# Performance work log

Measured on AMD Instinct MI355X. Metric: run time of the kernel, lower is better.

Reference implementation:

```python
"""Two-layer hybrid decoder trunk (YOCO-style dual path) with adaLN conditioning.

Layer 0 (self-decoder half): RMSNorm + adaLN -> Griffin RG-LRU recurrent block -> residual;
                             RMSNorm + adaLN -> SwiGLU FFN -> residual.
Shared K/V: RMSNorm + adaLN shift/scale of the stream after the last RG-LRU layer -> one K/V projection,
            blocked into 256-position blocks together with per-block key means (computed once).
Layer 1 (cross-decoder half): RMSNorm + adaLN -> MoBA block-sparse causal attention whose queries come
                             from this layer and whose keys/values/block means are the shared ones, with a
                             T5 relative-position bias -> residual; RMSNorm + adaLN -> SwiGLU FFN -> residual.
Final RMSNorm.

Inputs:  x (BATCH, SEQ, D_MODEL) float32, c (BATCH, D_MODEL) float32, plus parameters.
Output:  (BATCH, SEQ, D_MODEL).
"""
import math
import jax, jax.numpy as jnp
from jax import lax

D_MODEL = 1024
BATCH = 2
SEQ = 8192
DEPTH = 2

N_A_LAYERS = DEPTH // 2
N_B_LAYERS = DEPTH - N_A_LAYERS
LRU_WIDTH = 1280
LRU_BLOCK = 256
LRU_HEADS = LRU_WIDTH // LRU_BLOCK
CONV_WIDTH = 4
LRU_C = 8.0
N_HEADS = 8
N_KV_HEADS = 4
HEAD_DIM = 128
KV_GROUP = N_HEADS // N_KV_HEADS
MOBA_BLOCK = 256
MOBA_TOPK = 3
Q_CHUNK = 16
REL_BUCKETS = 32
REL_MAX_DIST = 128
D_FF = -(-8 * D_MODEL // (3 * 256)) * 256
RMS_EPS = 1e-6
NEG_INF = -1e30


def rmsnorm(x, g):
    xf = x.astype(jnp.float32)
    y = xf * lax.rsqrt(jnp.mean(xf * xf, axis=-1, keepdims=True) + RMS_EPS)
    return (y * g.astype(jnp.float32)).astype(x.dtype)


def modulate(h, shift, scale):
    return h * (1 + scale[:, None, :]) + shift[:, None, :]


def swiglu(h, w_gate, w_up, w_down):
    return (jax.nn.silu(h @ w_gate) * (h @ w_up)) @ w_down


def _lru_combine(left, right):
    a_l, b_l = left
    a_r, b_r = right
    return a_l * a_r, a_r * b_l + b_r


def rglru_mixer(h, w_in, conv_w, conv_b, w_gates, b_gates, lru_lambda, w_out):
    B, S, _ = h.shape
    u = h @ w_in
    y_br = jax.nn.gelu(u[..., :LRU_WIDTH])
    x_br = u[..., LRU_WIDTH:]
    xp = jnp.pad(x_br, ((0, 0), (CONV_WIDTH - 1, 0), (0, 0)))
    xc = sum(xp[:, k:k + S, :] * conv_w[k] for k in range(CONV_WIDTH)) + conv_b
    xb = xc.reshape(B, S, LRU_HEADS, LRU_BLOCK)
    g = jnp.einsum('bshi,hio->bsho', xb, w_gates)
    gr = g[..., :LRU_BLOCK].reshape(B, S, LRU_WIDTH) + b_gates[0]
    gi = g[..., LRU_BLOCK:].reshape(B, S, LRU_WIDTH) + b_gates[1]
    r = jax.nn.sigmoid(gr.astype(jnp.float32))
    i = jax.nn.sigmoid(gi.astype(jnp.float32))
    log_a = -LRU_C * r * jax.nn.softplus(-lru_lambda.astype(jnp.float32))
    a = jnp.exp(log_a)
    mult = jnp.sqrt(-jnp.expm1(2.0 * log_a))
    b = mult * (i * xc.astype(jnp.float32))
    _, hs = lax.associative_scan(_lru_combine, (a, b), axis=1)
    return (hs.astype(h.dtype) * y_br) @ w_out


def shared_kv(x, shift, scale, g, w_kv):
    B, S, _ = x.shape
    h = modulate(rmsnorm(x, g), shift, scale)
    kv = h @ w_kv
    nb = -(-S // MOBA_BLOCK)
    pad = nb * MOBA_BLOCK - S
    def blk(t):
        t = t.reshape(B, S, N_KV_HEADS, HEAD_DIM).transpose(0, 2, 1, 3)
        t = jnp.pad(t, ((0, 0), (0, 0), (0, pad), (0, 0)))
        return t.reshape(B, N_KV_HEADS, nb, MOBA_BLOCK, HEAD_DIM)
    k_blocks = blk(kv[..., :N_KV_HEADS * HEAD_DIM])
    v_blocks = blk(kv[..., N_KV_HEADS * HEAD_DIM:])
    k_mean = jnp.mean(k_blocks.astype(jnp.float32), axis=3)
    return k_blocks, v_blocks, k_mean


def t5_bucket(dist):
    dist = jnp.maximum(dist, 0)
    max_exact = REL_BUCKETS // 2
    d = jnp.maximum(dist, 1).astype(jnp.float32)
    large = max_exact + (jnp.log(d / max_exact) / math.log(REL_MAX_DIST / max_exact)
                         * (REL_BUCKETS - max_exact)).astype(jnp.int32)
    large = jnp.minimum(large, REL_BUCKETS - 1)
    return jnp.where(dist < max_exact, dist, large)


def moba_mixer(h, w_q, w_o, k_blocks, v_blocks, k_mean, rel_bias):
    B, S, _ = h.shape
    nb = k_blocks.shape[2]
    s_pad = nb * MOBA_BLOCK
    n_sel = min(MOBA_TOPK, nb)
    scale = HEAD_DIM ** -0.5
    q = (h @ w_q).reshape(B, S, N_HEADS, HEAD_DIM).transpose(0, 2, 1, 3)
    q = jnp.pad(q, ((0, 0), (0, 0), (0, s_pad - S), (0, 0)))
    kv_head = jnp.arange(N_HEADS) // KV_GROUP
    km = k_mean[:, kv_head]
    bi = jnp.arange(B)[:, None, None, None]
    kvh = kv_head[None, :, None, None]
    hi5 = jnp.arange(N_HEADS)[None, :, None, None, None]
    bias_tab = rel_bias.astype(jnp.float32)
    blk_pos = jnp.arange(MOBA_BLOCK)

    def chunk(ci):
        t0 = ci * Q_CHUNK
        qf = lax.dynamic_slice_in_dim(q, t0, Q_CHUNK, axis=2).astype(jnp.float32)
        pos = t0 + jnp.arange(Q_CHUNK)
        own = t0 // MOBA_BLOCK
        gate = jnp.einsum('bhcd,bhnd->bhcn', qf, km)
        gate = jnp.where(jnp.arange(nb) < own, gate, NEG_INF)
        _, idx = lax.top_k(gate, n_sel)
        sel_valid = jnp.arange(n_sel) < own
        ksel = k_blocks[bi, kvh, idx].astype(jnp.float32)
        vsel = v_blocks[bi, kvh, idx].astype(jnp.float32)
        s_sel = jnp.einsum('bhcd,bhcnkd->bhcnk', qf, ksel) * scale
        kpos_sel = idx[..., None] * MOBA_BLOCK + blk_pos
        dist_sel = pos[None, None, :, None, None] - kpos_sel
        s_sel = jnp.where(sel_valid[:, None], s_sel + bias_tab[hi5, t5_bucket(dist_sel)], NEG_INF)
        k_own = lax.dynamic_index_in_dim(k_blocks, own, axis=2, keepdims=False)[:, kv_head].astype(jnp.float32)
        v_own = lax.dynamic_index_in_dim(v_blocks, own, axis=2, keepdims=False)[:, kv_head].astype(jnp.float32)
        s_own = jnp.einsum('bhcd,bhkd->bhck', qf, k_own) * scale
        dist_own = pos[:, None] - (own * MOBA_BLOCK + blk_pos)[None, :]
        s_own = jnp.where(dist_own >= 0, s_own + bias_tab[:, t5_bucket(dist_own)], NEG_INF)
        logits = jnp.concatenate([s_sel.reshape(B, N_HEADS, Q_CHUNK, n_sel * MOBA_BLOCK), s_own], axis=-1)
        p = jax.nn.softmax(logits, axis=-1)
        p_sel = p[..., :n_sel * MOBA_BLOCK].reshape(B, N_HEADS, Q_CHUNK, n_sel, MOBA_BLOCK)
        p_own = p[..., n_sel * MOBA_BLOCK:]
        o = jnp.einsum('bhcnk,bhcnkd->bhcd', p_sel, vsel) + jnp.einsum('bhck,bhkd->bhcd', p_own, v_own)
        return o.astype(h.dtype)

    o = lax.map(chunk, jnp.arange(s_pad // Q_CHUNK))
    o = o.transpose(1, 0, 3, 2, 4).reshape(B, s_pad, N_HEADS * HEAD_DIM)[:, :S]
    return o @ w_o


def setup_inputs(seed: int = 0) -> dict:
    key = jax.random.key(seed)
    ks = jax.random.split(key, 32)
    nrm = lambda k, shape, s: jax.random.normal(k, shape, jnp.float32) * s
    D = D_MODEL
    u = jax.random.uniform(ks[10], (N_A_LAYERS, LRU_WIDTH), jnp.float32, 0.9, 0.999)
    a_base = u ** (1.0 / LRU_C)
    lru_lambda = jnp.log(a_base) - jnp.log1p(-a_base)
    return {
        "x": nrm(ks[0], (BATCH, SEQ, D), 1.0),
        "c": nrm(ks[1], (BATCH, D), 1.0),
        "mod_w": nrm(ks[2], (DEPTH, D, 6 * D), 0.5 * D ** -0.5),
        "mod_b": nrm(ks[3], (DEPTH, 6 * D), 0.02),
        "norm_mix": 1.0 + nrm(ks[4], (DEPTH, D), 0.02),
        "norm_ffn": 1.0 + nrm(ks[5], (DEPTH, D), 0.02),
        "lru_w_in": nrm(ks[6], (N_A_LAYERS, D, 2 * LRU_WIDTH), D ** -0.5),
        "lru_conv_w": nrm(ks[7], (N_A_LAYERS, CONV_WIDTH, LRU_WIDTH), CONV_WIDTH ** -0.5),
        "lru_conv_b": nrm(ks[8], (N_A_LAYERS, LRU_WIDTH), 0.02),
        "lru_w_gates": nrm(ks[9], (N_A_LAYERS, LRU_HEADS, LRU_BLOCK, 2 * LRU_BLOCK), LRU_BLOCK ** -0.5),
        "lru_b_gates": nrm(ks[11], (N_A_LAYERS, 2, LRU_WIDTH), 0.02),
        "lru_lambda": lru_lambda,
        "lru_w_out": nrm(ks[12], (N_A_LAYERS, LRU_WIDTH, D), LRU_WIDTH ** -0.5),
        "kv_mod_w": nrm(ks[13], (D, 2 * D), 0.5 * D ** -0.5),
        "kv_mod_b": nrm(ks[14], (2 * D,), 0.02),
        "kv_norm": 1.0 + nrm(ks[15], (D,), 0.02),
        "w_kv": nrm(ks[16], (D, 2 * N_KV_HEADS * HEAD_DIM), D ** -0.5),
        "attn_w_q": nrm(ks[17], (N_B_LAYERS, D, N_HEADS * HEAD_DIM), D ** -0.5),
        "attn_w_o": nrm(ks[18], (N_B_LAYERS, N_HEADS * HEAD_DIM, D), (N_HEADS * HEAD_DIM) ** -0.5),
        "rel_bias": nrm(ks[19], (N_HEADS, REL_BUCKETS), 0.2),
        "ffn_w_gate": nrm(ks[20], (DEPTH, D, D_FF), D ** -0.5),
        "ffn_w_up": nrm(ks[21], (DEPTH, D, D_FF), D ** -0.5),
        "ffn_w_down": nrm(ks[22], (DEPTH, D_FF, D), D_FF ** -0.5),
        "final_norm": 1.0 + nrm(ks[23], (D,), 0.02),
    }


def reference(x, c, mod_w, mod_b, norm_mix, norm_ffn, lru_w_in, lru_conv_w, lru_conv_b,
              lru_w_gates, lru_b_gates, lru_lambda, lru_w_out, kv_mod_w, kv_mod_b, kv_norm,
              w_kv, attn_w_q, attn_w_o, rel_bias, ffn_w_gate, ffn_w_up, ffn_w_down, final_norm):
    D = D_MODEL
    cs = jax.nn.silu(c)
    kv = None
    for l in range(DEPTH):
        if l == N_A_LAYERS:
            kv_mod = cs @ kv_mod_w + kv_mod_b
            kv = shared_kv(x, kv_mod[:, :D], kv_mod[:, D:], kv_norm, w_kv)
        mod = cs @ mod_w[l] + mod_b[l]
        sh_m, sc_m, g_m = mod[:, :D], mod[:, D:2 * D], mod[:, 2 * D:3 * D]
        sh_f, sc_f, g_f = mod[:, 3 * D:4 * D], mod[:, 4 * D:5 * D], mod[:, 5 * D:]
        h = modulate(rmsnorm(x, norm_mix[l]), sh_m, sc_m)
        if l < N_A_LAYERS:
            mix = rglru_mixer(h, lru_w_in[l], lru_conv_w[l], lru_conv_b[l], lru_w_gates[l],
                              lru_b_gates[l], lru_lambda[l], lru_w_out[l])
        else:
            j = l - N_A_LAYERS
            mix = moba_mixer(h, attn_w_q[j], attn_w_o[j], kv[0], kv[1], kv[2], rel_bias)
        x = x + g_m[:, None, :] * mix
        h = modulate(rmsnorm(x, norm_ffn[l]), sh_f, sc_f)
        x = x + g_f[:, None, :] * swiglu(h, ffn_w_gate[l], ffn_w_up[l], ffn_w_down[l])
    return rmsnorm(x, final_norm)
```

## Files before the change

### kernel.hip

```cpp
#include <hip/hip_runtime.h>
#include <cstdio>
#include <cstdint>
#include <cstddef>

#ifndef MK_N_LAUNCHES
#define MK_N_LAUNCHES 1
#endif

#define DRY_VARIANT 2
#define REPEAT_SET 0x0u
#define GAS __attribute__((address_space(1)))
#define LAS __attribute__((address_space(3)))
typedef unsigned short bf16;
typedef short bf16x8 __attribute__((ext_vector_type(8)));
typedef float f32x2 __attribute__((ext_vector_type(2)));
typedef float f32x4 __attribute__((ext_vector_type(4)));
typedef float f32x16 __attribute__((ext_vector_type(16)));
typedef unsigned u32x2 __attribute__((ext_vector_type(2)));
typedef unsigned u32x4 __attribute__((ext_vector_type(4)));
typedef __bf16 bf16x2_t __attribute__((ext_vector_type(2)));
typedef GAS unsigned gu32;

__device__ __forceinline__ unsigned pk2(float lo, float hi) { f32x2 v = {lo, hi}; return __builtin_bit_cast(unsigned, __builtin_convertvector(v, bf16x2_t)); }
__device__ __forceinline__ float bflo(unsigned u) { return __uint_as_float(u << 16); }
__device__ __forceinline__ float bfhi(unsigned u) { return __uint_as_float(u & 0xffff0000u); }
__device__ __forceinline__ void unpack8(const u32x4 v, float (&x)[8]) { x[0] = bflo(v.x); x[1] = bfhi(v.x); x[2] = bflo(v.y); x[3] = bfhi(v.y); x[4] = bflo(v.z); x[5] = bfhi(v.z); x[6] = bflo(v.w); x[7] = bfhi(v.w); }
__device__ __forceinline__ float fexp2(float x) { return __builtin_amdgcn_exp2f(x); }
__device__ __forceinline__ float frcp(float x) { return __builtin_amdgcn_rcpf(x); }
#define LOG2E 1.4426950408889634f

constexpr int BATCH = 2, SEQ = 8192, D = 1024, M = BATCH * SEQ;
constexpr int LW = 1280, LH = 5, LB = 256;
constexpr int FF = 2816;
constexpr int NH = 8, NKV = 4, HD = 128, BLK = 256, NB = SEQ / BLK;
constexpr float RMS_EPS = 1e-6f;

namespace pg8 {
constexpr int BM = 256, BK = 64, HALF = 128, HTB = HALF * BK * 2, STAGE_BYTES = 8 * HTB, NXCD = 8, WGM = 8;
__host__ __device__ __forceinline__ int lds_byte(int r, int c) { const int st = (r >> 4) * 2 + (c >> 5), rr = r & 15, cc = c & 31, ob = rr * 64 + cc * 2; return st * 1024 + (ob ^ (((ob >> 9) & 1) << 5)); }
__host__ __device__ __forceinline__ void stage_rc(int b, int& R, int& C) { const int st = b / 1024, sb = b % 1024, swz = sb ^ (((sb >> 9) & 1) << 5); R = (st >> 1) * 16 + swz / 64; C = (st & 1) * 32 + (swz % 64) / 2; }
__host__ __device__ __forceinline__ int perm32(int rho) { const int n = rho >> 4, i = rho & 15; return 8 * (i >> 2) + 4 * n + (i & 3); }

struct Unit { int pm, pn, acol; };
struct Gemm { const bf16* A; const bf16* Bt; int M, N, K, lda; };

struct StaticOrder {
    int nM, nN, nwg, G, c;
    __device__ void init(int M_, int N_, int G_, int c_) { nM = M_ / BM; nN = N_ / BM; nwg = nM * nN; G = G_; c = c_; }
    __device__ bool next(int i, Unit& u) const {
        const long L = (long)i * G + c; if (L >= nwg) return false;
        int wgid = (int)L; { const int q = nwg / NXCD, r = nwg % NXCD, xcd = wgid % NXCD, off = wgid / NXCD; wgid = (xcd < r ? xcd * (q + 1) : r * (q + 1) + (xcd - r) * q) + off; }
        const int nig = WGM * nN, gid = wgid / nig, fm = gid * WGM, gsz = (nM - fm) < WGM ? (nM - fm) : WGM;
        u.pm = fm + ((wgid % nig) % gsz); u.pn = (wgid % nig) / gsz; u.acol = 0; return true;
    }
};
struct GatesOrder {
    int G, c;
    __device__ bool next(int i, Unit& u) const { const int L = i * G + c; if (L >= 640) return false; u.pm = L / 10; u.pn = L - 10 * u.pm; u.acol = (u.pn >> 1) * 256; return true; }
};

template <class Epi, class Sched, bool ALIGN_EPI>
__device__ __forceinline__ void gemm_phase(LAS unsigned char* lds, const Gemm g, const Sched& S, const Epi& E) {
    int tid_ = threadIdx.x; asm volatile("" : "+v"(tid_));
    const int tid = tid_, wid = __builtin_amdgcn_readfirstlane(tid >> 6), lane = tid & 63, wr = wid >> 2, wc = wid & 3, fr = lane & 15, fq = lane >> 4;
    int K_ = g.K, lda_ = g.lda; asm volatile("" : "+s"(K_), "+s"(lda_));
    const int K = K_, nt = K / BK, lda = lda_;
    unsigned voffA[2], voffB[2];
#pragma unroll
    for (int i = 0; i < 2; ++i) { int R, C; stage_rc(tid * 16 + i * 8192, R, C); const int Rb = Epi::PERM ? ((R & ~31) + perm32(R & 31)) : R;
        voffA[i] = (unsigned)(R * lda + C) * 2u; voffB[i] = (unsigned)(Rb * K + C) * 2u; }
    const size_t kstep = (size_t)(BK * 2);
    const size_t hsA = (size_t)HALF * lda * 2, hsB = (size_t)HALF * K * 2;
    const size_t tsA = 2 * hsA, tsB = 2 * hsB;
    const unsigned ldsw = (unsigned)wid * 1024u;
    const int aoff = lds_byte(wr * 64 + fr, fq * 8), boff = lds_byte(wc * 32 + fr, fq * 8);
#define PG8_SA(b, h) (((b) * 2 + (h)) * HTB)
#define PG8_SB(b, h) ((4 + (b) * 2 + (h)) * HTB)
#define PG8_STAGE(bufoff, gbase, voff) do { _Pragma("unroll") for (int _i = 0; _i < 2; ++_i) \
        __builtin_amdgcn_global_load_lds((const unsigned*)((const char*)(gbase) + (voff)[_i]), (LAS unsigned*)(lds + (bufoff) + ldsw + _i * 8192), 16, 0, 0); } while (0)
#define PG8_LDA(dst, b, h) do { _Pragma("unroll") for (int m = 0; m < 4; ++m) _Pragma("unroll") for (int k = 0; k < 2; ++k) dst[m][k] = *(const LAS bf16x8*)(lds + PG8_SA(b, h) + aoff + m * 2048 + k * 1024); } while (0)
#define PG8_LDB(dst, b, h) do { _Pragma("unroll") for (int n = 0; n < 2; ++n) _Pragma("unroll") for (int k = 0; k < 2; ++k) dst[n][k] = *(const LAS bf16x8*)(lds + PG8_SB(b, h) + boff + n * 2048 + k * 1024); } while (0)
#define PG8_MMA(ai, bj, At, Bt) do { __builtin_amdgcn_s_setprio(1); _Pragma("unroll") for (int m = 0; m < 4; ++m) _Pragma("unroll") for (int n = 0; n < 2; ++n) _Pragma("unroll") for (int k = 0; k < 2; ++k) \
        acc[ai][bj][m][n] = __builtin_amdgcn_mfma_f32_16x16x32_bf16(Bt[n][k], At[m][k], acc[ai][bj][m][n], 0, 0, 0); __builtin_amdgcn_s_setprio(0); } while (0)
#define PG8_WAIT_V(n) asm volatile("s_waitcnt vmcnt(" #n ")" ::: "memory")
#define PG8_WAIT_L(n) asm volatile("s_waitcnt lgkmcnt(" #n ")" ::: "memory")
#define PG8_BAR __builtin_amdgcn_s_barrier()
#define PG8_SCHED __builtin_amdgcn_sched_barrier(0)
    Unit cur, nxt; int ui = 0;
    if (!S.next(0, cur)) return;
    f32x4 acc[2][2][4][2];
#pragma unroll
    for (int a = 0; a < 2; ++a)
#pragma unroll
        for (int b = 0; b < 2; ++b)
#pragma unroll
            for (int m = 0; m < 4; ++m)
#pragma unroll
                for (int n = 0; n < 2; ++n) acc[a][b][m][n] = (f32x4){0.f, 0.f, 0.f, 0.f};
    bf16x8 At[4][2], B0[2][2], B1[2][2];
    const char* cA = (const char*)g.A + (size_t)cur.pm * tsA + (size_t)cur.acol * 2; const char* cB = (const char*)g.Bt + (size_t)cur.pn * tsB;
    PG8_STAGE(PG8_SB(0, 0), cB, voffB); PG8_STAGE(PG8_SB(0, 1), cB + hsB, voffB); PG8_STAGE(PG8_SA(0, 0), cA, voffA); PG8_STAGE(PG8_SA(0, 1), cA + hsA, voffA);
    if (wr == 1) PG8_BAR;
    PG8_WAIT_V(2); PG8_BAR;
    PG8_STAGE(PG8_SB(1, 0), cB + kstep, voffB); PG8_STAGE(PG8_SA(1, 0), cA + kstep, voffA); PG8_STAGE(PG8_SB(1, 1), cB + hsB + kstep, voffB);
    PG8_WAIT_V(6); PG8_BAR;
    for (;;) {
        const bool has_next = S.next(ui + 1, nxt);
        const char* nA = has_next ? (const char*)g.A + (size_t)nxt.pm * tsA + (size_t)nxt.acol * 2 : cA; const char* nB = has_next ? (const char*)g.Bt + (size_t)nxt.pn * tsB : cB;
        for (int t = 0; t < nt; t += 2) {
            const bool last = (t == nt - 2);
            const char* a1 = cA + (size_t)(t + 1) * kstep;
            const char* a2 = last ? nA : cA + (size_t)(t + 2) * kstep; const char* b2 = last ? nB : cB + (size_t)(t + 2) * kstep;
            const char* a3 = a2 + kstep; const char* b3 = b2 + kstep;
            PG8_LDB(B0, 0, 0); PG8_LDB(B1, 0, 1); PG8_SCHED; PG8_LDA(At, 0, 0); PG8_STAGE(PG8_SA(1, 1), a1 + hsA, voffA);
            PG8_WAIT_V(8); PG8_WAIT_L(0); PG8_BAR; PG8_MMA(0, 0, At, B0); PG8_MMA(0, 1, At, B1); PG8_BAR; PG8_SCHED;
            PG8_LDA(At, 0, 1); PG8_STAGE(PG8_SB(0, 0), b2, voffB); PG8_STAGE(PG8_SB(0, 1), b2 + hsB, voffB); PG8_STAGE(PG8_SA(0, 0), a2, voffA);
            PG8_WAIT_V(8); PG8_WAIT_L(0); PG8_BAR; PG8_MMA(1, 0, At, B0); PG8_MMA(1, 1, At, B1); PG8_BAR; PG8_SCHED;
            PG8_LDB(B0, 1, 0); PG8_LDB(B1, 1, 1); PG8_SCHED; PG8_LDA(At, 1, 0); PG8_STAGE(PG8_SA(0, 1), a2 + hsA, voffA);
            PG8_WAIT_V(8); PG8_WAIT_L(0); PG8_BAR; PG8_MMA(0, 0, At, B0); PG8_MMA(0, 1, At, B1); PG8_BAR; PG8_SCHED;
            PG8_LDA(At, 1, 1); PG8_STAGE(PG8_SB(1, 0), b3, voffB); PG8_STAGE(PG8_SB(1, 1), b3 + hsB, voffB); PG8_STAGE(PG8_SA(1, 0), a3, voffA);
            PG8_WAIT_V(8); PG8_WAIT_L(0); PG8_BAR; PG8_MMA(1, 0, At, B0); PG8_MMA(1, 1, At, B1); PG8_BAR; PG8_SCHED;
        }
        if constexpr (ALIGN_EPI) { if (wr == 0) PG8_BAR; }
        E(acc, cur, wr, wc, fr, fq);
        if (!has_next) break;
#pragma unroll
        for (int a = 0; a < 2; ++a)
#pragma unroll
            for (int b = 0; b < 2; ++b)
#pragma unroll
                for (int m = 0; m < 4; ++m)
#pragma unroll
                    for (int n = 0; n < 2; ++n) acc[a][b][m][n] = (f32x4){0.f, 0.f, 0.f, 0.f};
        cur = nxt; cA = nA; cB = nB; ++ui;
        if constexpr (ALIGN_EPI) { if (wr == 1) PG8_BAR; }
    }
    PG8_WAIT_V(0);
    if constexpr (!ALIGN_EPI) { if (wr == 0) PG8_BAR; }
    PG8_BAR;
#undef PG8_SA
#undef PG8_SB
#undef PG8_STAGE
#undef PG8_LDA
#undef PG8_LDB
#undef PG8_MMA
#undef PG8_WAIT_V
#undef PG8_WAIT_L
#undef PG8_BAR
#undef PG8_SCHED
}

typedef f32x4 AccT[2][2][4][2];

struct EpiPlain {
    static constexpr bool PERM = true;
    bf16* O; int ldc; float scale;
    __device__ __forceinline__ void operator()(const AccT& acc, const Unit& u, int wr, int wc, int fr, int fq) const {
        const int row0 = u.pm * BM + wr * 64 + fr, col0 = u.pn * BM + wc * 32 + 8 * fq;
#pragma unroll
        for (int ai = 0; ai < 2; ++ai)
#pragma unroll
            for (int m = 0; m < 4; ++m) { bf16* rowp = O + (size_t)(row0 + ai * HALF + m * 16) * ldc + col0;
#pragma unroll
                for (int bj = 0; bj < 2; ++bj) { const f32x4 v0 = acc[ai][bj][m][0] * scale, v1 = acc[ai][bj][m][1] * scale;
                    u32x4 w; w.x = pk2(v0[0], v0[1]); w.y = pk2(v0[2], v0[3]); w.z = pk2(v1[0], v1[1]); w.w = pk2(v1[2], v1[3]);
                    *(u32x4*)(rowp + bj * HALF) = w; } }
    }
};
__device__ __forceinline__ float gelu_tanh(float v) {
    const float u2 = v * (1.5957691216057308f + 0.07135481627260025f * v * v);
    return v * frcp(1.0f + fexp2(-u2 * LOG2E));
}
struct EpiInProj {
    static constexpr bool PERM = true;
    bf16* Y; bf16* XB;
    __device__ __forceinline__ void operator()(const AccT& acc, const Unit& u, int wr, int wc, int fr, int fq) const {
        const int row0 = u.pm * BM + wr * 64 + fr; int colt = u.pn * BM; const bool isy = colt < LW; bf16* base = isy ? Y : XB; if (!isy) colt -= LW;
        const int col0 = colt + wc * 32 + 8 * fq;
#pragma unroll
        for (int ai = 0; ai < 2; ++ai)
#pragma unroll
            for (int m = 0; m < 4; ++m) { bf16* rowp = base + (size_t)(row0 + ai * HALF + m * 16) * LW + col0;
#pragma unroll
                for (int bj = 0; bj < 2; ++bj) { f32x4 v0 = acc[ai][bj][m][0], v1 = acc[ai][bj][m][1];
                    if (isy) {
#pragma unroll
                        for (int j = 0; j < 4; ++j) { v0[j] = gelu_tanh(v0[j]); v1[j] = gelu_tanh(v1[j]); } }
                    u32x4 w; w.x = pk2(v0[0], v0[1]); w.y = pk2(v0[2], v0[3]); w.z = pk2(v1[0], v1[1]); w.w = pk2(v1[2], v1[3]);
                    *(u32x4*)(rowp + bj * HALF) = w; } }
    }
};
struct EpiGates {
    static constexpr bool PERM = true;
    const bf16* XC; bf16* LA; bf16* BBo; const float* bgr; const float* bgi; const float* c8;
    __device__ __forceinline__ void operator()(const AccT& acc, const Unit& u, int wr, int wc, int fr, int fq) const {
        const int row0 = u.pm * BM + wr * 64 + fr; const int ch0 = (u.pn >> 1) * 256 + (u.pn & 1) * 128 + wc * 32 + 8 * fq;
        float br[8], bi[8], cc[8];
#pragma unroll
        for (int j = 0; j < 8; ++j) { br[j] = -LOG2E * bgr[ch0 + j]; bi[j] = -LOG2E * bgi[ch0 + j]; cc[j] = c8[ch0 + j]; }
#pragma unroll
        for (int ai = 0; ai < 2; ++ai)
#pragma unroll
            for (int m = 0; m < 4; ++m) { const size_t off = (size_t)(row0 + ai * HALF + m * 16) * LW + ch0;
                float xc[8]; unpack8(*(const u32x4*)(XC + off), xc);
                float la[8], bb[8];
#pragma unroll
                for (int n = 0; n < 2; ++n)
#pragma unroll
                    for (int j = 0; j < 4; ++j) { const int e = 4 * n + j;
                        const float r = frcp(1.0f + fexp2(acc[ai][0][m][n][j] * (-LOG2E) + br[e])), ig = frcp(1.0f + fexp2(acc[ai][1][m][n][j] * (-LOG2E) + bi[e]));
                        const float l = -cc[e] * r; const float a2 = fexp2((2.0f * LOG2E) * l);
                        la[e] = l; bb[e] = __builtin_sqrtf(1.0f - a2) * (ig * xc[e]); }
                u32x4 w; w.x = pk2(la[0], la[1]); w.y = pk2(la[2], la[3]); w.z = pk2(la[4], la[5]); w.w = pk2(la[6], la[7]);
                *(u32x4*)(LA + off) = w;
                w.x = pk2(bb[0], bb[1]); w.y = pk2(bb[2], bb[3]); w.z = pk2(bb[4], bb[5]); w.w = pk2(bb[6], bb[7]);
                *(u32x4*)(BBo + off) = w;
                asm volatile("" ::: "memory"); }
    }
};
struct EpiSwiGLU {
    static constexpr bool PERM = true;
    bf16* HF;
    __device__ __forceinline__ void operator()(const AccT& acc, const Unit& u, int wr, int wc, int fr, int fq) const {
        const int row0 = u.pm * BM + wr * 64 + fr, col0 = u.pn * HALF + wc * 32 + 8 * fq;
#pragma unroll
        for (int ai = 0; ai < 2; ++ai)
#pragma unroll
            for (int m = 0; m < 4; ++m) { float o[8];
#pragma unroll
                for (int n = 0; n < 2; ++n)
#pragma unroll
                    for (int j = 0; j < 4; ++j) { const float gt = acc[ai][0][m][n][j], up = acc[ai][1][m][n][j]; o[4 * n + j] = gt * frcp(1.0f + fexp2(-gt * LOG2E)) * up; }
                u32x4 w; w.x = pk2(o[0], o[1]); w.y = pk2(o[2], o[3]); w.z = pk2(o[4], o[5]); w.w = pk2(o[6], o[7]);
                *(u32x4*)(HF + (size_t)(row0 + ai * HALF + m * 16) * FF + col0) = w; }
    }
};
struct EpiResid {
    static constexpr bool PERM = true;
    const void* resid; void* out; const float* gv; int gstride; int rbf, obf;
    __device__ __forceinline__ void operator()(const AccT& acc, const Unit& u, int wr, int wc, int fr, int fq) const {
        const int row0 = u.pm * BM + wr * 64 + fr, col0 = u.pn * BM + wc * 32 + 8 * fq; const float* gp = gv + (size_t)(u.pm >> 5) * gstride + col0;
        f32x4 gg[2][2];
#pragma unroll
        for (int bj = 0; bj < 2; ++bj)
#pragma unroll
            for (int n = 0; n < 2; ++n) gg[bj][n] = *(const f32x4*)(gp + bj * HALF + 4 * n);
#pragma unroll
        for (int ai = 0; ai < 2; ++ai)
#pragma unroll
            for (int m = 0; m < 4; ++m) { const size_t off = (size_t)(row0 + ai * HALF + m * 16) * D + col0;
#pragma unroll
                for (int bj = 0; bj < 2; ++bj) { const size_t o = off + bj * HALF; f32x4 r0, r1;
                    if (rbf) { const u32x4 w = *(const u32x4*)((const bf16*)resid + o); r0 = (f32x4){bflo(w.x), bfhi(w.x), bflo(w.y), bfhi(w.y)}; r1 = (f32x4){bflo(w.z), bfhi(w.z), bflo(w.w), bfhi(w.w)}; }
                    else { r0 = __builtin_nontemporal_load((const f32x4*)((const float*)resid + o)); r1 = __builtin_nontemporal_load((const f32x4*)((const float*)resid + o + 4)); }
                    const f32x4 x0 = r0 + gg[bj][0] * acc[ai][bj][m][0], x1 = r1 + gg[bj][1] * acc[ai][bj][m][1];
                    if (obf) { u32x4 w; w.x = pk2(x0[0], x0[1]); w.y = pk2(x0[2], x0[3]); w.z = pk2(x1[0], x1[1]); w.w = pk2(x1[2], x1[3]); *(u32x4*)((bf16*)out + o) = w; }
                    else { *(f32x4*)((float*)out + o) = x0; *(f32x4*)((float*)out + o + 4) = x1; } } }
    }
};
}

constexpr size_t MiB = 1u << 20;
constexpr size_t WS_CTL = 0, CTL_ZERO_BYTES = 1 * MiB;
constexpr int CW_TMO = 0, CW_BAR = 4096, CW_LCNT = 16384;
constexpr size_t WS_MOD0 = 1 * MiB, WS_MOD1 = WS_MOD0 + 65536, WS_KVMOD = WS_MOD1 + 65536, WS_C8 = WS_KVMOD + 32768, WS_KM = WS_C8 + 8192;
constexpr size_t WS_SA = 250 * MiB, WS_SB = 253 * MiB;
constexpr size_t WS_ML = 5 * MiB;
constexpr size_t WS_WIN = 8 * MiB, WS_WG = 13 * MiB, WS_WOUT = 15 * MiB, WS_WKV = 18 * MiB, WS_WQ = 20 * MiB, WS_WO = 22 * MiB;
constexpr size_t WS_WGU0 = 24 * MiB, WS_WGU1 = 35 * MiB, WS_WD0 = 46 * MiB, WS_WD1 = 52 * MiB;
constexpr size_t ACT = 58 * MiB;
constexpr size_t WS_H_L0 = ACT, WS_Y = ACT + 32 * MiB, WS_XB = ACT + 72 * MiB, WS_XC = ACT + 112 * MiB, WS_BB = ACT + 152 * MiB;
constexpr size_t WS_H_F0 = ACT, WS_HF0 = ACT + 32 * MiB;
constexpr size_t WS_XS = 224 * MiB;
constexpr size_t DO_QB = 0, DO_KB = 32 * MiB, DO_VT = 48 * MiB;
constexpr size_t WS_LIST = ACT, WS_OP = ACT + 16 * MiB;
constexpr size_t WS_HKV = ACT + 16 * MiB, WS_H_L1 = ACT + 48 * MiB;
constexpr size_t WS_H_F1 = ACT + 112 * MiB, WS_HF1 = ACT;
constexpr size_t WS_END = 256 * MiB;
constexpr int LIST_CAP = 16384;

constexpr int RING_OFF = 0, RING_BYTES = 131072;
constexpr int LDSCTL_OFF = RING_BYTES, MISC_OFF = LDSCTL_OFF + 320;
constexpr int BT_OFF = LDSCTL_OFF + 512;
constexpr int PRE_OFF = BT_OFF + 4096;
constexpr int LDS_BYTES = 147456;
static_assert(PRE_OFF + 2048 <= LDS_BYTES, "LDS map");

#define RLX_AGENT __ATOMIC_RELAXED, __HIP_MEMORY_SCOPE_AGENT
#define LDS_WAIT() asm volatile("s_waitcnt lgkmcnt(0)" ::: "memory")

#define XB_TMO      128
#define XB_XCNT(j)  (256  + 64 * (j))
#define XB_XSUB(j)  (1280 + 64 * (j))
#define XB_XGEN(j)  (2304 + 64 * (j))
#define XB_TOP      3328
#define XB_TOPGEN   3392
#define XCD_BAR_WORDS 3456
#define XB_SPIN_CAP (1u << 18)
__device__ __forceinline__ unsigned xb_ld(unsigned* p)              { return __hip_atomic_load(p, __ATOMIC_RELAXED, __HIP_MEMORY_SCOPE_AGENT); }
__device__ __forceinline__ unsigned xb_add(unsigned* p, unsigned v) { return __hip_atomic_fetch_add(p, v, __ATOMIC_RELAXED, __HIP_MEMORY_SCOPE_AGENT); }
__device__ __forceinline__ unsigned xb_xcc_id() { return (unsigned)__builtin_amdgcn_s_getreg((3 << 11) | 20) & 0xFu; }
#define XB_SPIN(cond, bar) do { unsigned _sp = 0; while (cond) { __builtin_amdgcn_s_sleep(1); \
    if ((++_sp & 255u) == 0u) { if (xb_ld(&(bar)[XB_TMO])) break; if (_sp > XB_SPIN_CAP) { atomicAdd(&(bar)[XB_TMO], 1u); break; } } } } while (0)
struct XcdBarrier { unsigned* bar; unsigned x; volatile LAS unsigned* st; };
__device__ __forceinline__ XcdBarrier xcd_barrier_post(unsigned* bar, volatile LAS unsigned* st) {
    XcdBarrier b; b.bar = bar; b.x = xb_xcc_id(); b.st = st;
    if (threadIdx.x == 0) (void)xb_add(&bar[XB_XCNT(b.x)], 1u);
    return b;
}
__device__ __forceinline__ void xcd_barrier_complete(unsigned* bar, unsigned x, unsigned& nloc, unsigned& nx) {
    const unsigned G = gridDim.x * gridDim.y * gridDim.z;
    unsigned sum, cnt, mine, sp = 0u;
    for (;;) {
        sum = 0u; cnt = 0u; mine = 0u;
#pragma nounroll
        for (unsigned j = 0; j < 16; ++j) { const unsigned c = xb_ld(&bar[XB_XCNT(j)]); sum += c; cnt += (c > 0u) ? 1u : 0u; mine = (j == x) ? c : mine; }
        if (sum == G) break;
        __builtin_amdgcn_s_sleep(1);
        if ((++sp & 255u) == 0u) { if (xb_ld(&bar[XB_TMO])) break; if (sp > XB_SPIN_CAP) { atomicAdd(&bar[XB_TMO], 1u); break; } }
    }
    nloc = mine > 0u ? mine : 1u; nx = cnt > 0u ? cnt : 1u;
}
__device__ __forceinline__ void xcd_barrier(const XcdBarrier& b) {
    asm volatile("s_waitcnt vmcnt(0)" ::: "memory");
    __syncthreads();
    int tid0_ = threadIdx.x; asm volatile("" : "+v"(tid0_));
    if (tid0_ == 0) {
        unsigned* bar = b.bar;
        __builtin_amdgcn_s_waitcnt(0);
        unsigned nloc = b.st[0], nx = b.st[1];
        if (nloc == 0u) { xcd_barrier_complete(bar, b.x, nloc, nx); b.st[0] = nloc; b.st[1] = nx; }
        const unsigned old = xb_add(&bar[XB_XSUB(b.x)], 1u);
        const unsigned gen = old / nloc;
        if (old + 1u == (gen + 1u) * nloc) {
            __builtin_amdgcn_fence(__ATOMIC_RELEASE, "agent");
            asm volatile("s_waitcnt vmcnt(0)" ::: "memory");
            const unsigned og = xb_add(&bar[XB_TOP], 1u);
            const unsigned tg = og / nx;
            if (og + 1u == (tg + 1u) * nx) xb_add(&bar[XB_TOPGEN], 1u);
            else XB_SPIN(xb_ld(&bar[XB_TOPGEN]) == tg, bar);
            __builtin_amdgcn_fence(__ATOMIC_ACQUIRE, "agent");
            xb_add(&bar[XB_XGEN(b.x)], 1u);
            asm volatile("s_waitcnt vmcnt(0)" ::: "memory");
        } else {
            XB_SPIN(xb_ld(&bar[XB_XGEN(b.x)]) == gen, bar);
            __builtin_amdgcn_fence(__ATOMIC_ACQUIRE, "agent");
            asm volatile("s_waitcnt vmcnt(0)" ::: "memory");
        }
    }
    __syncthreads();
}

struct Args { const float* in[24]; float* out; unsigned char* ws; int ph_lo, ph_hi; };
static_assert(offsetof(Args, out) == 192 && offsetof(Args, ws) == 200, "kernarg layout");
struct Frame {
    LAS unsigned char* lds;
    int tid, lane, wave, G, bid, dry;
    const __attribute__((address_space(4))) unsigned char* kp; float* out; unsigned char* ws;
};
#define CAS __attribute__((address_space(4)))
#define ARG_IN(F, i) (((const float* const CAS*)(F).kp)[(i)])
enum { I_X = 0, I_C, I_MODW, I_MODB, I_NMIX, I_NFFN, I_WIN, I_CONVW, I_CONVB, I_WGATES, I_BGATES, I_LAMBDA, I_WOUT, I_KVMODW, I_KVMODB, I_KVNORM, I_WKV, I_WQ, I_WO, I_RELB, I_FGATE, I_FUP, I_FDOWN, I_FNORM };

__device__ __forceinline__ void fresh_ids(Frame& F) {
    int t = threadIdx.x; asm volatile("" : "+v"(t)); F.tid = t; F.lane = t & 63; F.wave = __builtin_amdgcn_readfirstlane(t >> 6);
    const CAS unsigned char* kp = (const CAS unsigned char*)__builtin_amdgcn_kernarg_segment_ptr(); asm volatile("" : "+s"(kp)); F.kp = kp;
    F.out = *(float* const CAS*)(kp + 192); F.ws = *(unsigned char* const CAS*)(kp + 200);
    int g = gridDim.x; asm volatile("" : "+s"(g)); F.G = g;
    int bx = blockIdx.x; asm volatile("" : "+s"(bx)); F.bid = bx;
}
__device__ __forceinline__ float wave_sum(float v) {
#pragma unroll
    for (int o = 1; o < 64; o <<= 1) v += __shfl_xor(v, o);
    return v;
}

__device__ __forceinline__ void p_modgemv(Frame& F) {
    LAS float* cs = (LAS float*)(F.lds + RING_OFF);
    LAS float* red = cs + 2048;
    for (int i = F.tid; i < 2048; i += 512) { const float c = ARG_IN(F, I_C)[i]; cs[i] = c * frcp(1.0f + fexp2(-c * LOG2E)); }
    __syncthreads();
    for (int it = F.bid; it < 224; it += F.G) {
        const float* W; const float* bias; float* out; int N, g;
        if (it < 96) { W = ARG_IN(F, I_MODW); N = 6 * D; g = it; bias = ARG_IN(F, I_MODB); out = (float*)(F.ws + WS_MOD0); }
        else if (it < 192) { W = ARG_IN(F, I_MODW) + (size_t)D * 6 * D; N = 6 * D; g = it - 96; bias = ARG_IN(F, I_MODB) + 6 * D; out = (float*)(F.ws + WS_MOD1); }
        else { W = ARG_IN(F, I_KVMODW); N = 2 * D; g = it - 192; bias = ARG_IN(F, I_KVMODB); out = (float*)(F.ws + WS_KVMOD); }
        const int col = g * 64 + F.lane; const int k0 = 128 * F.wave;
        const float* wp = W + (size_t)k0 * N + col;
        float a0 = 0.f, a1 = 0.f;
#pragma unroll 16
        for (int j = 0; j < 128; ++j) { const float w = __builtin_nontemporal_load(wp + (size_t)j * N); a0 += cs[k0 + j] * w; a1 += cs[1024 + k0 + j] * w; }
        red[(F.wave * 2 + 0) * 64 + F.lane] = a0; red[(F.wave * 2 + 1) * 64 + F.lane] = a1;
        __syncthreads();
        if (F.tid < 128) { const int b = F.tid >> 6, l = F.tid & 63; float s = 0.f;
#pragma unroll
            for (int w = 0; w < 8; ++w) s += red[(w * 2 + b) * 64 + l];
            out[(size_t)b * N + g * 64 + l] = s + bias[g * 64 + l]; }
        __syncthreads();
    }
}
struct TItem { const float* src; bf16* dst; int N, K, k0, n0, drow0; };
__device__ __forceinline__ void ti_load(const TItem& t, float (&wv)[32], int lane) {
#pragma unroll
    for (int i = 0; i < 32; ++i) wv[i] = __builtin_nontemporal_load(t.src + (size_t)(t.k0 + 2 * i + (lane >> 5)) * t.N + t.n0 + (lane & 31));
}
__device__ __forceinline__ void ti_store(const TItem& t, const float (&wv)[32], LAS float* scr, int lane) {
#pragma unroll
    for (int i = 0; i < 32; ++i) scr[(2 * i + (lane >> 5)) * 33 + (lane & 31)] = wv[i];
    LDS_WAIT(); asm volatile("" ::: "memory");
    const int c = lane & 7;
#pragma unroll
    for (int j = 0; j < 4; ++j) { const int n = (lane >> 3) + 8 * j; const LAS float* q = scr + (8 * c) * 33 + n;
        u32x4 o; o.x = pk2(q[0 * 33], q[1 * 33]); o.y = pk2(q[2 * 33], q[3 * 33]); o.z = pk2(q[4 * 33], q[5 * 33]); o.w = pk2(q[6 * 33], q[7 * 33]);
        *(GAS u32x4*)(t.dst + (size_t)(t.drow0 + n) * t.K + t.k0 + 8 * c) = o; }
    LDS_WAIT(); asm volatile("" ::: "memory");
}
__device__ __forceinline__ TItem ti_get(Frame& F, int stage, int r) {
    unsigned char* ws = F.ws; TItem t;
    constexpr int I_IN = (D / 64) * (2 * LW / 32), I_G = LH * (LB / 64) * (2 * LB / 32), I_SQ = (D / 64) * (D / 32), I_FU = (D / 64) * (FF / 32);
    if (stage == 0) {
        if (r < I_IN) { const int nb = 2 * LW / 32; t = TItem{ARG_IN(F, I_WIN), (bf16*)(ws + WS_WIN), 2 * LW, D, 64 * (r / nb), 32 * (r % nb), 32 * (r % nb)}; return t; } r -= I_IN;
        if (r < I_G) { const int h = r / 64, rr = r % 64, n0 = 32 * (rr % 16);
            t = TItem{ARG_IN(F, I_WGATES) + (size_t)h * LB * 2 * LB, (bf16*)(ws + WS_WG), 2 * LB, LB, 64 * (rr / 16), n0, (2 * h + ((n0 % 256) / 128)) * 256 + 128 * (n0 / 256) + (n0 % 128)}; return t; } r -= I_G;
        { const int nb = D / 32; t = TItem{ARG_IN(F, I_WOUT), (bf16*)(ws + WS_WOUT), D, LW, 64 * (r / nb), 32 * (r % nb), 32 * (r % nb)}; return t; }
    }
    const int l = stage - 1;
    if (stage == 2) {
        if (r < 3 * I_SQ) { const int w = r / I_SQ, rr = r % I_SQ, nb = D / 32;
            t = TItem{w == 0 ? ARG_IN(F, I_WKV) : (w == 1 ? ARG_IN(F, I_WQ) : ARG_IN(F, I_WO)), (bf16*)(ws + (w == 0 ? WS_WKV : (w == 1 ? WS_WQ : WS_WO))), D, D, 64 * (rr / nb), 32 * (rr % nb), 32 * (rr % nb)}; return t; } r -= 3 * I_SQ;
    }
    if (r < 2 * I_FU) { const int up = r / I_FU, rr = r % I_FU, nb = FF / 32, n0 = 32 * (rr % nb);
        t = TItem{(up ? ARG_IN(F, I_FUP) : ARG_IN(F, I_FGATE)) + (size_t)l * D * FF, (bf16*)(ws + (l ? WS_WGU1 : WS_WGU0)), FF, D, 64 * (rr / nb), n0, 256 * (n0 / 128) + 128 * up + (n0 % 128)}; return t; } r -= 2 * I_FU;
    { const int nb = D / 32; t = TItem{ARG_IN(F, I_FDOWN) + (size_t)l * FF * D, (bf16*)(ws + (l ? WS_WD1 : WS_WD0)), D, FF, 64 * (r / nb), 32 * (r % nb), 32 * (r % nb)}; return t; }
}
__device__ __forceinline__ void p_weights(Frame& F, int stage, int gw, int NGW) {
    LAS float* scr = (LAS float*)(F.lds + RING_OFF + 16384 + F.wave * 12288);
    constexpr int I_IN = (D / 64) * (2 * LW / 32), I_G = LH * (LB / 64) * (2 * LB / 32), I_OUT = (LW / 64) * (D / 32), I_SQ = (D / 64) * (D / 32), I_FU = (D / 64) * (FF / 32), I_FD = (FF / 64) * (D / 32);
    const int nitems = stage == 0 ? I_IN + I_G + I_OUT : (stage == 1 ? 2 * I_FU + I_FD : 3 * I_SQ + 2 * I_FU + I_FD);
    if (stage == 0)
        for (int i = F.bid * 512 + F.tid; i < LW; i += F.G * 512) { const float x = -ARG_IN(F, I_LAMBDA)[i]; const float sp = fmaxf(x, 0.f) + log1pf(__expf(-fabsf(x))); ((float*)(F.ws + WS_C8))[i] = 8.0f * sp; }
    int it = gw; if (it >= nitems) return;
    float va[32], vb[32];
    TItem ta = ti_get(F, stage, it), tb = ta; ti_load(ta, va, F.lane);
    for (;;) {
        const int it2 = it + NGW; const bool m2 = it2 < nitems;
        if (m2) { tb = ti_get(F, stage, it2); ti_load(tb, vb, F.lane); }
        ti_store(ta, va, scr, F.lane);
        if (!m2) break;
        const int it3 = it2 + NGW; const bool m3 = it3 < nitems;
        if (m3) { ta = ti_get(F, stage, it3); ti_load(ta, va, F.lane); }
        ti_store(tb, vb, scr, F.lane);
        if (!m3) break;
        it = it3;
    }
}
__device__ __forceinline__ void p_weights_bubble(Frame& F, int stage) {
    const int G = F.G, rounds = (640 + G - 1) / G, full = 640 - (rounds - 1) * G;
    if (F.dry) return;
    if (full < G) { if (F.bid >= full) p_weights(F, stage, (F.bid - full) * 8 + F.wave, (G - full) * 8); }
    else p_weights(F, stage, F.bid * 8 + F.wave, G * 8);
}
template <int NOUT, bool XBF>
__device__ __forceinline__ void norm_mod_rows(Frame& F, const void* X, const float* g0, const float* sh0, const float* sc0, int bs0, bf16* o0,
                                              const float* g1, const float* sh1, const float* sc1, int bs1, bf16* o1) {
    const int gw = F.bid * 8 + F.wave, NGW = F.G * 8;
    for (int b = 0; b < BATCH; ++b) {
        f32x4 gs0[4], sv0[4], gs1[4], sv1[4];
#pragma unroll
        for (int j = 0; j < 4; ++j) { const int c = 8 * (F.lane + 64 * (j >> 1)) + 4 * (j & 1);
            const f32x4 g = *(const f32x4*)(g0 + c), sc = *(const f32x4*)(sc0 + (size_t)b * bs0 + c); gs0[j] = g * (sc + 1.0f); sv0[j] = *(const f32x4*)(sh0 + (size_t)b * bs0 + c);
            if (NOUT == 2) { const f32x4 gB = *(const f32x4*)(g1 + c), scB = *(const f32x4*)(sc1 + (size_t)b * bs1 + c); gs1[j] = gB * (scB + 1.0f); sv1[j] = *(const f32x4*)(sh1 + (size_t)b * bs1 + c); } }
        u32x4 rawb[2]; f32x4 rawf[4];
        auto load_row = [&](int m) {
            if constexpr (XBF) { const u32x4* xr = (const u32x4*)((const bf16*)X + (size_t)m * D) + F.lane; rawb[0] = xr[0]; rawb[1] = xr[64]; }
            else { const f32x4* xr = (const f32x4*)((const float*)X + (size_t)m * D) + 2 * F.lane; rawf[0] = __builtin_nontemporal_load(xr); rawf[1] = __builtin_nontemporal_load(xr + 1); rawf[2] = __builtin_nontemporal_load(xr + 128); rawf[3] = __builtin_nontemporal_load(xr + 129); } };
        int m = b * SEQ + gw; const int mend = (b + 1) * SEQ;
        if (m < mend) load_row(m);
        for (; m < mend; m += NGW) {
            f32x4 v[4]; float s = 0.f;
            if constexpr (XBF) {
#pragma unroll
                for (int jj = 0; jj < 2; ++jj) { const u32x4 w = rawb[jj]; v[2 * jj] = (f32x4){bflo(w.x), bfhi(w.x), bflo(w.y), bfhi(w.y)}; v[2 * jj + 1] = (f32x4){bflo(w.z), bfhi(w.z), bflo(w.w), bfhi(w.w)}; }
            } else {
#pragma unroll
                for (int j = 0; j < 4; ++j) v[j] = rawf[j]; }
            if (m + NGW < mend) load_row(m + NGW);
#pragma unroll
            for (int j = 0; j < 4; ++j) s += (v[j].x * v[j].x + v[j].y * v[j].y) + (v[j].z * v[j].z + v[j].w * v[j].w);
            const float rstd = 1.0f / sqrtf(wave_sum(s) * (1.0f / D) + RMS_EPS);
            u32x4* p0 = (u32x4*)(o0 + (size_t)m * D) + F.lane;
#pragma unroll
            for (int jj = 0; jj < 2; ++jj) { const f32x4 y0 = v[2 * jj] * rstd * gs0[2 * jj] + sv0[2 * jj], y1 = v[2 * jj + 1] * rstd * gs0[2 * jj + 1] + sv0[2 * jj + 1];
                u32x4 w; w.x = pk2(y0.x, y0.y); w.y = pk2(y0.z, y0.w); w.z = pk2(y1.x, y1.y); w.w = pk2(y1.z, y1.w); p0[64 * jj] = w; }
            if (NOUT == 2) { u32x4* p1 = (u32x4*)(o1 + (size_t)m * D) + F.lane;
#pragma unroll
                for (int jj = 0; jj < 2; ++jj) { const f32x4 y0 = v[2 * jj] * rstd * gs1[2 * jj] + sv1[2 * jj], y1 = v[2 * jj + 1] * rstd * gs1[2 * jj + 1] + sv1[2 * jj + 1];
                    u32x4 w; w.x = pk2(y0.x, y0.y); w.y = pk2(y0.z, y0.w); w.z = pk2(y1.x, y1.y); w.w = pk2(y1.z, y1.w); p1[64 * jj] = w; } }
        }
    }
}
__device__ __forceinline__ void final_norm_rows(Frame& F, const float* X, float* O, const float* g) {
    const int gw = F.bid * 8 + F.wave, NGW = F.G * 8;
    f32x4 gg[4];
#pragma unroll
    for (int j = 0; j < 4; ++j) gg[j] = *(const f32x4*)(g + 4 * (F.lane + 64 * j));
    f32x4 nx[4];
    int m = gw;
    if (m < M) { const f32x4* xr = (const f32x4*)(X + (size_t)m * D) + F.lane;
#pragma unroll
        for (int j = 0; j < 4; ++j) nx[j] = xr[64 * j]; }
    for (; m < M; m += NGW) {
        f32x4 v[4]; float s = 0.f;
#pragma unroll
        for (int j = 0; j < 4; ++j) v[j] = nx[j];
        if (m + NGW < M) { const f32x4* xr = (const f32x4*)(X + (size_t)(m + NGW) * D) + F.lane;
#pragma unroll
            for (int j = 0; j < 4; ++j) nx[j] = xr[64 * j]; }
#pragma unroll
        for (int j = 0; j < 4; ++j) s += (v[j].x * v[j].x + v[j].y * v[j].y) + (v[j].z * v[j].z + v[j].w * v[j].w);
        const float rstd = 1.0f / sqrtf(wave_sum(s) * (1.0f / D) + RMS_EPS);
        f32x4* orow = (f32x4*)(O + (size_t)m * D) + F.lane;
#pragma unroll
        for (int j = 0; j < 4; ++j) __builtin_nontemporal_store(v[j] * rstd * gg[j], orow + 64 * j);
    }
}

__device__ __forceinline__ void p_conv(Frame& F) {
    const bf16* XB = (const bf16*)(F.ws + WS_XB); bf16* XC = (bf16*)(F.ws + WS_XC);
    const float* cw = ARG_IN(F, I_CONVW); const float* cb = ARG_IN(F, I_CONVB);
    const int NT = F.G * 512;
    for (int gid = F.bid * 512 + F.tid; gid < (M / 32) * (LW / 8); gid += NT) {
        const int cg = gid % (LW / 8), chunk = gid / (LW / 8), ch = cg * 8, m0 = chunk * 32;
        float w0[8], w1[8], w2[8], w3[8], bb[8];
#pragma unroll
        for (int e = 0; e < 8; ++e) { w0[e] = cw[ch + e]; w1[e] = cw[LW + ch + e]; w2[e] = cw[2 * LW + ch + e]; w3[e] = cw[3 * LW + ch + e]; bb[e] = cb[ch + e]; }
        float x3[8], x2[8], x1[8], x0[8];
        if ((m0 % SEQ) == 0) {
#pragma unroll
            for (int e = 0; e < 8; ++e) { x3[e] = 0.f; x2[e] = 0.f; x1[e] = 0.f; }
        } else {
            unpack8(*(const u32x4*)(XB + (size_t)(m0 - 3) * LW + ch), x3); unpack8(*(const u32x4*)(XB + (size_t)(m0 - 2) * LW + ch), x2); unpack8(*(const u32x4*)(XB + (size_t)(m0 - 1) * LW + ch), x1);
        }
#pragma unroll 4
        for (int r = 0; r < 32; ++r) {
            unpack8(*(const u32x4*)(XB + (size_t)(m0 + r) * LW + ch), x0);
            float o[8];
#pragma unroll
            for (int e = 0; e < 8; ++e) { o[e] = bb[e] + w0[e] * x3[e] + w1[e] * x2[e] + w2[e] * x1[e] + w3[e] * x0[e]; x3[e] = x2[e]; x2[e] = x1[e]; x1[e] = x0[e]; }
            u32x4 w; w.x = pk2(o[0], o[1]); w.y = pk2(o[2], o[3]); w.z = pk2(o[4], o[5]); w.w = pk2(o[6], o[7]);
            *(u32x4*)(XC + (size_t)(m0 + r) * LW + ch) = w;
        }
    }
}
constexpr int SCH = 32, NCH = SEQ / SCH, CG = LW / 8;
__device__ __forceinline__ void p_scan1(Frame& F) {
    const u32x4* LA = (const u32x4*)(F.ws + WS_XB); const u32x4* BB = (const u32x4*)(F.ws + WS_BB);
    float* SA = (float*)(F.ws + WS_SA); float* SB = (float*)(F.ws + WS_SB);
    const int NT = F.G * 512;
    for (int gid = F.bid * 512 + F.tid; gid < BATCH * NCH * CG; gid += NT) {
        const int g = gid % CG, bc = gid / CG;
        const u32x4* la = LA + (size_t)bc * SCH * CG + g; const u32x4* bb = BB + (size_t)bc * SCH * CG + g;
        float h[8], sm[8];
#pragma unroll
        for (int e = 0; e < 8; ++e) { h[e] = 0.f; sm[e] = 0.f; }
#pragma unroll 1
        for (int r0 = 0; r0 < SCH; r0 += 16) {
            u32x4 lv[16], bv[16];
#pragma unroll
            for (int r = 0; r < 16; ++r) { lv[r] = la[(size_t)(r0 + r) * CG]; bv[r] = bb[(size_t)(r0 + r) * CG]; }
#pragma unroll
            for (int r = 0; r < 16; ++r) { float l[8], u[8]; unpack8(lv[r], l); unpack8(bv[r], u);
#pragma unroll
                for (int e = 0; e < 8; ++e) { h[e] = fexp2(l[e] * LOG2E) * h[e] + u[e]; sm[e] += l[e]; } }
        }
        f32x4* sa = (f32x4*)(SA + (size_t)bc * LW + 8 * g); f32x4* sb = (f32x4*)(SB + (size_t)bc * LW + 8 * g);
        sa[0] = (f32x4){fexp2(sm[0] * LOG2E), fexp2(sm[1] * LOG2E), fexp2(sm[2] * LOG2E), fexp2(sm[3] * LOG2E)};
        sa[1] = (f32x4){fexp2(sm[4] * LOG2E), fexp2(sm[5] * LOG2E), fexp2(sm[6] * LOG2E), fexp2(sm[7] * LOG2E)};
        sb[0] = (f32x4){h[0], h[1], h[2], h[3]}; sb[1] = (f32x4){h[4], h[5], h[6], h[7]};
    }
}
__device__ __forceinline__ void p_scan_carry(Frame& F) {
    const float* SA = (const float*)(F.ws + WS_SA); float* SB = (float*)(F.ws + WS_SB);
    LAS float* segA = (LAS float*)(F.lds + RING_OFF); LAS float* segB = segA + 512;
    const int seg = F.tid >> 5, cl = F.tid & 31;
    for (int it = F.bid; it < BATCH * (LW / 32); it += F.G) {
        const int b = it / (LW / 32), ch = (it % (LW / 32)) * 32 + cl;
        const size_t base = (size_t)(b * NCH + 16 * seg) * LW + ch;
        float a[16], bq[16];
#pragma unroll
        for (int j = 0; j < 16; ++j) { a[j] = SA[base + (size_t)j * LW]; bq[j] = SB[base + (size_t)j * LW]; }
        float A = 1.f, B = 0.f;
#pragma unroll
        for (int j = 0; j < 16; ++j) { B = a[j] * B + bq[j]; A *= a[j]; }
        segA[seg * 32 + cl] = A; segB[seg * 32 + cl] = B;
        __syncthreads();
        float H = 0.f;
        for (int s2 = 0; s2 < seg; ++s2) H = segA[s2 * 32 + cl] * H + segB[s2 * 32 + cl];
#pragma unroll
        for (int j = 0; j < 16; ++j) { SB[base + (size_t)j * LW] = H; H = a[j] * H + bq[j]; }
        __syncthreads();
    }
}
__device__ __forceinline__ void p_scan2(Frame& F) {
    const u32x4* LA = (const u32x4*)(F.ws + WS_XB); const u32x4* BB = (const u32x4*)(F.ws + WS_BB);
    u32x4* Y = (u32x4*)(F.ws + WS_Y); u32x4* YO = F.dry ? (u32x4*)(F.ws + WS_XC) : Y;
    const float* SB = (const float*)(F.ws + WS_SB);
    const int NT = F.G * 512;
    for (int gid = F.bid * 512 + F.tid; gid < BATCH * NCH * CG; gid += NT) {
        const int g = gid % CG, bc = gid / CG;
        const size_t base = (size_t)bc * SCH * CG + g;
        float h[8];
        { const f32x4 c0 = *(const f32x4*)(SB + (size_t)bc * LW + 8 * g), c1 = *(const f32x4*)(SB + (size_t)bc * LW + 8 * g + 4);
          h[0] = c0.x; h[1] = c0.y; h[2] = c0.z; h[3] = c0.w; h[4] = c1.x; h[5] = c1.y; h[6] = c1.z; h[7] = c1.w; }
#pragma unroll 1
        for (int r0 = 0; r0 < SCH; r0 += 8) {
            u32x4 lv[8], bv[8], yv[8];
#pragma unroll
            for (int r = 0; r < 8; ++r) { const size_t o = base + (size_t)(r0 + r) * CG; lv[r] = LA[o]; bv[r] = BB[o]; yv[r] = Y[o]; }
#pragma unroll
            for (int r = 0; r < 8; ++r) { float l[8], u[8], y[8]; unpack8(lv[r], l); unpack8(bv[r], u); unpack8(yv[r], y);
#pragma unroll
                for (int e = 0; e < 8; ++e) h[e] = fexp2(l[e] * LOG2E) * h[e] + u[e];
                u32x4 w; w.x = pk2(h[0] * y[0], h[1] * y[1]); w.y = pk2(h[2] * y[2], h[3] * y[3]); w.z = pk2(h[4] * y[4], h[5] * y[5]); w.w = pk2(h[6] * y[6], h[7] * y[7]);
                YO[base + (size_t)(r0 + r) * CG] = w; }
        }
    }
}

__device__ __forceinline__ void p_kmean(Frame& F) {
    if (F.dry && DRY_VARIANT == 5) return;
    const bf16* KB = (const bf16*)((unsigned char*)F.out + DO_KB); float* KM = (float*)(F.ws + WS_KM);
    LAS float* red = (LAS float*)(F.lds + RING_OFF);
    const int dg = F.lane & 15, rg = F.wave * 4 + (F.lane >> 4);
    for (int it = F.bid; it < BATCH * NKV * NB; it += F.G) {
        const int n = it % NB, kvh = (it / NB) % NKV, b = it / (NB * NKV);
        const u32x4* kp = (const u32x4*)(KB + (size_t)(b * SEQ + n * BLK + rg * 8) * (NKV * HD) + kvh * HD) + dg;
        float sm[8];
#pragma unroll
        for (int e = 0; e < 8; ++e) sm[e] = 0.f;
        u32x4 kv[8];
#pragma unroll
        for (int r = 0; r < 8; ++r) kv[r] = kp[(size_t)r * (NKV * HD / 8)];
#pragma unroll
        for (int r = 0; r < 8; ++r) { float x[8]; unpack8(kv[r], x);
#pragma unroll
            for (int e = 0; e < 8; ++e) sm[e] += x[e]; }
#pragma unroll
        for (int e = 0; e < 8; ++e) red[rg * 128 + 8 * dg + e] = sm[e];
        __syncthreads();
        if (F.tid < 128) { float t = 0.f;
#pragma unroll
            for (int w = 0; w < 32; ++w) t += red[w * 128 + F.tid];
            KM[(size_t)it * HD + F.tid] = t * (1.0f / BLK); }
        __syncthreads();
    }
}
#define MFMA32(a, b, c) __builtin_amdgcn_mfma_f32_32x32x16_bf16((a), (b), (c), 0, 0, 0)
__device__ __forceinline__ void top3_insert(float g, int n, float& v0, float& v1, float& v2, int& i0, int& i1, int& i2) {
    const bool c0 = g > v0, c1 = g > v1, c2 = g > v2;
    const float nv2 = c1 ? v1 : (c2 ? g : v2); const int ni2 = c1 ? i1 : (c2 ? n : i2);
    const float nv1 = c0 ? v0 : (c1 ? g : v1); const int ni1 = c0 ? i0 : (c1 ? n : i1);
    v0 = c0 ? g : v0; i0 = c0 ? n : i0; v1 = nv1; i1 = ni1; v2 = nv2; i2 = ni2;
}
__device__ __forceinline__ void gate_group(const bf16* QB, const bf16x8 (&kh)[8], const bf16x8 (&kl)[8], LAS int* cntl, int b, int tg, int h, int kvh, int li, int hi, int own,
                                           int& s0, int& s1, int& s2, int& p0, int& p1, int& p2) {
    const int t = tg + li;
    const bf16* qp = QB + (size_t)(b * SEQ + t) * D + h * HD + 8 * hi;
    f32x16 acc;
#pragma unroll
    for (int r = 0; r < 16; ++r) acc[r] = 0.f;
#pragma unroll
    for (int ks = 0; ks < 8; ++ks) { const bf16x8 qf = *(const bf16x8*)(qp + 16 * ks); acc = MFMA32(kh[ks], qf, acc); acc = MFMA32(kl[ks], qf, acc); }
    int i0 = -1, i1 = -1, i2 = -1; float v0 = -3.0e38f, v1 = -3.0e38f, v2 = -3.0e38f;
#pragma unroll
    for (int r = 0; r < 16; ++r) { const int n = (r & 3) + 8 * (r >> 2) + 4 * hi; top3_insert(n < own ? acc[r] : -3.0e38f, n, v0, v1, v2, i0, i1, i2); }
    const float w0 = __shfl_xor(v0, 32), w1 = __shfl_xor(v1, 32), w2 = __shfl_xor(v2, 32);
    const int j0 = __shfl_xor(i0, 32), j1 = __shfl_xor(i1, 32), j2 = __shfl_xor(i2, 32);
    top3_insert(j0 >= 0 ? w0 : -3.0e38f, j0, v0, v1, v2, i0, i1, i2);
    top3_insert(j1 >= 0 ? w1 : -3.0e38f, j1, v0, v1, v2, i0, i1, i2);
    top3_insert(j2 >= 0 ? w2 : -3.0e38f, j2, v0, v1, v2, i0, i1, i2);
    s0 = i0; s1 = i1; s2 = i2; p0 = 0; p1 = 0; p2 = 0;
    if (hi == 0) {
        if (i0 >= 0) p0 = __hip_atomic_fetch_add(&cntl[kvh * NB + i0], 1, __ATOMIC_RELAXED, __HIP_MEMORY_SCOPE_WORKGROUP);
        if (i1 >= 0) p1 = __hip_atomic_fetch_add(&cntl[kvh * NB + i1], 1, __ATOMIC_RELAXED, __HIP_MEMORY_SCOPE_WORKGROUP);
        if (i2 >= 0) p2 = __hip_atomic_fetch_add(&cntl[kvh * NB + i2], 1, __ATOMIC_RELAXED, __HIP_MEMORY_SCOPE_WORKGROUP);
    }
}
__device__ __forceinline__ void p_gate(Frame& F) {
    const bf16* QB = (const bf16*)((unsigned char*)F.out + DO_QB); const float* KM = (const float*)(F.ws + WS_KM);
    unsigned* LIST = (unsigned*)(F.ws + (F.dry ? WS_OP : WS_LIST)); unsigned* gcnt = (unsigned*)(F.ws + WS_CTL) + CW_LCNT + (F.dry ? 256 : 0);
    LAS int* cntl = (LAS int*)(F.lds + RING_OFF);
    const int h = F.wave, kvh = h >> 1, li = F.lane & 31, hi = F.lane >> 5;
    for (int tile = F.bid; tile < M / 64; tile += F.G) {
        const int b = tile / (SEQ / 64), t0 = (tile % (SEQ / 64)) * 64, own = t0 / BLK;
        if (F.tid < 256) cntl[F.tid] = 0;
        __syncthreads();
        bf16x8 kh[8], kl[8];
        { const float* kmp = KM + ((size_t)((b * NKV + kvh) * NB + li)) * HD + 8 * hi;
#pragma unroll
          for (int ks = 0; ks < 8; ++ks) { const f32x4 a = *(const f32x4*)(kmp + 16 * ks), c = *(const f32x4*)(kmp + 16 * ks + 4);
              u32x4 wh; wh.x = pk2(a.x, a.y); wh.y = pk2(a.z, a.w); wh.z = pk2(c.x, c.y); wh.w = pk2(c.z, c.w);
              u32x4 wl; wl.x = pk2(a.x - bflo(wh.x), a.y - bfhi(wh.x)); wl.y = pk2(a.z - bflo(wh.y), a.w - bfhi(wh.y)); wl.z = pk2(c.x - bflo(wh.z), c.y - bfhi(wh.z)); wl.w = pk2(c.z - bflo(wh.w), c.w - bfhi(wh.w));
              kh[ks] = __builtin_bit_cast(bf16x8, wh); kl[ks] = __builtin_bit_cast(bf16x8, wl); } }
        int sa0, sa1, sa2, pa0, pa1, pa2, sb0, sb1, sb2, pb0, pb1, pb2;
        gate_group(QB, kh, kl, cntl, b, t0, h, kvh, li, hi, own, sa0, sa1, sa2, pa0, pa1, pa2);
        gate_group(QB, kh, kl, cntl, b, t0 + 32, h, kvh, li, hi, own, sb0, sb1, sb2, pb0, pb1, pb2);
        __syncthreads();
        if (F.tid < 128) { const int c = cntl[F.tid]; int base = 0; if (c > 0) base = (int)atomicAdd(&gcnt[b * 128 + F.tid], (unsigned)c); cntl[128 + F.tid] = base; }
        __syncthreads();
        if (hi == 0) {
            const size_t lb = (size_t)(b * 128 + kvh * NB); const int cb = 128 + kvh * NB;
            const unsigned ea = ((unsigned)(t0 + li) << 3) | ((unsigned)(h & 1) << 2), eb = ((unsigned)(t0 + 32 + li) << 3) | ((unsigned)(h & 1) << 2);
            if (sa0 >= 0) LIST[(lb + sa0) * LIST_CAP + cntl[cb + sa0] + pa0] = ea | 0u;
            if (sa1 >= 0) LIST[(lb + sa1) * LIST_CAP + cntl[cb + sa1] + pa1] = ea | 1u;
            if (sa2 >= 0) LIST[(lb + sa2) * LIST_CAP + cntl[cb + sa2] + pa2] = ea | 2u;
            if (sb0 >= 0) LIST[(lb + sb0) * LIST_CAP + cntl[cb + sb0] + pb0] = eb | 0u;
            if (sb1 >= 0) LIST[(lb + sb1) * LIST_CAP + cntl[cb + sb1] + pb1] = eb | 1u;
            if (sb2 >= 0) LIST[(lb + sb2) * LIST_CAP + cntl[cb + sb2] + pb2] = eb | 2u;
        }
        __syncthreads();
    }
}

constexpr int HBUF = 65536;
__device__ __forceinline__ void build_bias_table(Frame& F) {
    LAS float* BT = (LAS float*)(F.lds + BT_OFF);
    for (int i = F.tid; i < NH * 128; i += 512) { const int h = i >> 7, d = i & 127; int bk;
        if (d < 16) bk = d; else { bk = 16 + (int)(logf((float)d / 16.0f) / 2.0794415416798357f * 16.0f); bk = bk < 31 ? bk : 31; }
        BT[i] = ARG_IN(F, I_RELB)[h * 32 + bk] * LOG2E; }
}
__device__ __forceinline__ void glds_half(Frame& F, int b, int kvh, int n, int half, int buf) {
    int ln = F.lane; asm volatile("" : "+v"(ln));
    const int wv = F.wave;
    const char* kb = (const char*)((const bf16*)((unsigned char*)F.out + DO_KB) + (size_t)(b * SEQ + n * BLK + half * 128 + 16 * wv) * (NKV * HD) + kvh * HD);
    const char* vb = (const char*)((const bf16*)((unsigned char*)F.out + DO_VT) + (size_t)(kvh * HD + 16 * wv) * M + b * SEQ + n * BLK + half * 128);
    const int r4 = ln >> 4, slot = ln & 15;
#pragma unroll
    for (int i = 0; i < 4; ++i) { const int rr = 4 * i + r4; const unsigned ko = (unsigned)(rr * (NKV * HD) * 2 + ((slot ^ rr) << 4));
        __builtin_amdgcn_global_load_lds((const unsigned*)(kb + ko), (LAS unsigned*)(F.lds + RING_OFF + buf * HBUF + (wv * 4 + i) * 1024), 16, 0, 0); }
#pragma unroll
    for (int i = 0; i < 4; ++i) { const int rr = 4 * i + r4; const unsigned vo = (unsigned)rr * (unsigned)(M * 2) + (unsigned)((slot ^ rr) << 4);
        __builtin_amdgcn_global_load_lds((const unsigned*)(vb + vo), (LAS unsigned*)(F.lds + RING_OFF + buf * HBUF + 32768 + (wv * 4 + i) * 1024), 16, 0, 0); }
}
#define ATT_WAIT_BAR() do { asm volatile("s_waitcnt vmcnt(0) lgkmcnt(0)" ::: "memory"); __builtin_amdgcn_s_barrier(); asm volatile("" ::: "memory"); } while (0)
struct AttState { f32x16 o[4]; float m, l; };
template <int MODE>
__device__ __forceinline__ void attn_tile(Frame& F, AttState& st, const bf16x8 (&qf)[8], const int kbase, const int vbase, int kt, int qpos, int hbase, float cb) {
    const int hi = F.lane >> 5;
    const LAS float* BT = (const LAS float*)(F.lds + BT_OFF) + hbase;
    const LAS unsigned char* hb = F.lds + RING_OFF + (kt >> 1) * HBUF;
    const int kl = kt & 1;
    f32x16 s[2];
#pragma unroll
    for (int sub = 0; sub < 2; ++sub) {
        f32x16 a;
#pragma unroll
        for (int r = 0; r < 16; ++r) a[r] = 0.f;
#pragma unroll
        for (int ks = 0; ks < 8; ++ks) { const bf16x8 kf = *(const LAS bf16x8*)(hb + (kbase ^ (ks << 5)) + (64 * kl + 32 * sub) * 256); a = MFMA32(kf, qf[ks], a); }
        s[sub] = a;
    }
    float mx = -1.0e30f;
#pragma unroll
    for (int sub = 0; sub < 2; ++sub)
#pragma unroll
        for (int r = 0; r < 16; ++r) { const int key = 64 * kt + 32 * sub + (r & 7) + 8 * hi + 16 * (r >> 3);
            float v = s[sub][r];
            if (MODE == 0) v += cb;
            else { const int dist = qpos - key; const int idx = dist < 0 ? 0 : (dist > 127 ? 127 : dist); v += BT[idx]; if (MODE == 2 && dist < 0) v = -1.0e30f; }
            s[sub][r] = v; mx = fmaxf(mx, v); }
    mx = fmaxf(mx, __shfl_xor(mx, 32));
    if (__any(mx > st.m)) {
        const float mnew = fmaxf(st.m, mx), alpha = fexp2(st.m - mnew);
        st.m = mnew; st.l *= alpha;
#pragma unroll
        for (int db = 0; db < 4; ++db) st.o[db] = st.o[db] * alpha;
    }
    const float mcur = st.m;
    float ls = 0.f;
#pragma unroll
    for (int sub = 0; sub < 2; ++sub) {
        bf16x8 pf[2];
#pragma unroll
        for (int sh = 0; sh < 2; ++sh) { float p[8];
#pragma unroll
            for (int j = 0; j < 8; ++j) { p[j] = fexp2(s[sub][8 * sh + j] - mcur); ls += p[j]; }
            u32x4 w; w.x = pk2(p[0], p[1]); w.y = pk2(p[2], p[3]); w.z = pk2(p[4], p[5]); w.w = pk2(p[6], p[7]);
            pf[sh] = __builtin_bit_cast(bf16x8, w); }
#pragma unroll
        for (int db = 0; db < 4; ++db)
#pragma unroll
            for (int sh = 0; sh < 2; ++sh) { const bf16x8 vf = *(const LAS bf16x8*)(hb + 32768 + (vbase ^ ((kl * 4 + sub * 2 + sh) << 5)) + db * 32 * 256);
                st.o[db] = MFMA32(vf, pf[sh], st.o[db]); }
    }
    st.l += ls;
}
__device__ __forceinline__ void attn_lane_offsets(int lane, int& kbase, int& vbase) {
    const int i = lane & 31, hi = lane >> 5;
    const int pi = (i & ~12) | ((i & 8) >> 1) | ((i & 4) << 1);
    kbase = pi * 256 + (((hi ^ pi) & 15) << 4);
    vbase = i * 256 + (((hi ^ i) & 15) << 4);
}
__device__ __forceinline__ void attn_init(AttState& st) {
#pragma unroll
    for (int db = 0; db < 4; ++db)
#pragma unroll
        for (int r = 0; r < 16; ++r) st.o[db][r] = 0.f;
    st.m = -1.0e30f; st.l = 0.f;
}
__device__ __forceinline__ void store_row16(const f32x16 (&o)[4], float scale, bf16* rowp, int hi) {
#pragma unroll
    for (int db = 0; db < 4; ++db)
#pragma unroll
        for (int g = 0; g < 4; g += 2) {
            unsigned a0 = pk2(o[db][4 * g] * scale, o[db][4 * g + 1] * scale), a1 = pk2(o[db][4 * g + 2] * scale, o[db][4 * g + 3] * scale);
            unsigned b0 = pk2(o[db][4 * g + 4] * scale, o[db][4 * g + 5] * scale), b1 = pk2(o[db][4 * g + 6] * scale, o[db][4 * g + 7] * scale);
            const auto r0 = __builtin_amdgcn_permlane32_swap(a0, b0, false, false); const auto r1 = __builtin_amdgcn_permlane32_swap(a1, b1, false, false);
            u32x4 w; w.x = r0[0]; w.y = r1[0]; w.z = r0[1]; w.w = r1[1];
            *(u32x4*)(rowp + 32 * db + 8 * (g + hi)) = w; }
}
__device__ __forceinline__ void addrow16(f32x16 (&o)[4], float cs, const bf16* rowp, int hi) {
#pragma unroll
    for (int db = 0; db < 4; ++db)
#pragma unroll
        for (int g = 0; g < 4; g += 2) {
            const u32x4 w = *(const u32x4*)(rowp + 32 * db + 8 * (g + hi));
            const auto r0 = __builtin_amdgcn_permlane32_swap(w.x, w.z, false, false); const auto r1 = __builtin_amdgcn_permlane32_swap(w.y, w.w, false, false);
            o[db][4 * g] += cs * bflo(r0[0]); o[db][4 * g + 1] += cs * bfhi(r0[0]); o[db][4 * g + 2] += cs * bflo(r1[0]); o[db][4 * g + 3] += cs * bfhi(r1[0]);
            o[db][4 * g + 4] += cs * bflo(r0[1]); o[db][4 * g + 5] += cs * bfhi(r0[1]); o[db][4 * g + 6] += cs * bflo(r1[1]); o[db][4 * g + 7] += cs * bfhi(r1[1]); }
}
__device__ __forceinline__ unsigned pk4_fp8(float a, float b, float c, float d) { unsigned w = 0; w = __builtin_amdgcn_cvt_pk_fp8_f32(a, b, w, false); w = __builtin_amdgcn_cvt_pk_fp8_f32(c, d, w, true); return w; }
__device__ __forceinline__ void store_row_fp8(const f32x16 (&o)[4], float scale, unsigned char* rowp, int hi) {
#pragma unroll
    for (int db = 0; db < 4; ++db) {
        unsigned W[4];
#pragma unroll
        for (int g = 0; g < 4; ++g) W[g] = pk4_fp8(o[db][4 * g] * scale, o[db][4 * g + 1] * scale, o[db][4 * g + 2] * scale, o[db][4 * g + 3] * scale);
        const auto r0 = __builtin_amdgcn_permlane32_swap(W[0], W[2], false, false);
        const auto r1 = __builtin_amdgcn_permlane32_swap(W[1], W[3], false, false);
        u32x4 w; w.x = r0[0]; w.y = r0[1]; w.z = r1[0]; w.w = r1[1];
        *(u32x4*)(rowp + 32 * db + 16 * hi) = w; }
}
__device__ __forceinline__ void addrow_fp8(f32x16 (&o)[4], float cs, const unsigned char* rowp, int hi) {
#pragma unroll
    for (int db = 0; db < 4; ++db) {
        const u32x4 x = *(const u32x4*)(rowp + 32 * db + 16 * hi);
        const auto r0 = __builtin_amdgcn_permlane32_swap(x.x, x.y, false, false);
        const auto r1 = __builtin_amdgcn_permlane32_swap(x.z, x.w, false, false);
        const unsigned G[4] = {r0[0], r1[0], r0[1], r1[1]};
#pragma unroll
        for (int g = 0; g < 4; ++g) { o[db][4 * g] += cs * __builtin_amdgcn_cvt_f32_fp8(G[g], 0); o[db][4 * g + 1] += cs * __builtin_amdgcn_cvt_f32_fp8(G[g], 1);
            o[db][4 * g + 2] += cs * __builtin_amdgcn_cvt_f32_fp8(G[g], 2); o[db][4 * g + 3] += cs * __builtin_amdgcn_cvt_f32_fp8(G[g], 3); } }
}
__device__ __forceinline__ int find_list(const LAS int* pre, int item) {
    int lo = 0, hi = 256;
#pragma unroll
    for (int it = 0; it < 8; ++it) { const int mid = (lo + hi) >> 1; if (pre[mid] <= item) lo = mid; else hi = mid; }
    return __builtin_amdgcn_readfirstlane(lo);
}

__device__ __forceinline__ void p_attn_sparse(Frame& F) {
    const bf16* QB = (const bf16*)((unsigned char*)F.out + DO_QB); const unsigned* LIST = (const unsigned*)(F.ws + WS_LIST);
    unsigned* gcnt = (unsigned*)(F.ws + WS_CTL) + CW_LCNT;
    bf16* OP = (bf16*)(F.ws + WS_OP); f32x2* ML = (f32x2*)(F.ws + WS_ML);
    LAS int* pre = (LAS int*)(F.lds + PRE_OFF);
    LAS int* cnts = pre + 264;
    build_bias_table(F);
    if (F.tid < 256) { const int c = (int)__hip_atomic_load(gcnt + F.tid, RLX_AGENT); cnts[F.tid] = c; pre[F.tid + 1] = (c + 255) >> 8; }
    __syncthreads();
    if (F.tid == 0) { int s = 0; pre[0] = 0; for (int i = 1; i <= 256; ++i) { s += pre[i]; pre[i] = s; } }
    __syncthreads();
    const int total = (F.dry && DRY_VARIANT == 3) ? 0 : pre[256];
    int kbase, vbase; attn_lane_offsets(F.lane, kbase, vbase);
    const int hi = F.lane >> 5;
    int item = F.bid;
    int l = 0;
    unsigned ent = 0; bf16x8 qf[8]; bool valid = false;
#define SPARSE_FETCH_ENT(l_, item_) do { const int chunk_ = (item_) - pre[l_]; const int cnt_ = cnts[l_]; const int ri_ = chunk_ * 256 + F.wave * 32 + (F.lane & 31); \
        ent = LIST[(size_t)(l_) * LIST_CAP + (ri_ < cnt_ ? ri_ : cnt_ - 1)]; } while (0)
#define SPARSE_FETCH_Q(l_) do { const int t_ = (int)(ent >> 3), h_ = 2 * (((l_) >> 5) & 3) + (int)((ent >> 2) & 1u); const unsigned mrow_ = (unsigned)(((l_) >> 7) * SEQ + t_); \
        _Pragma("unroll") for (int ks = 0; ks < 8; ++ks) qf[ks] = *(const bf16x8*)(QB + (mrow_ * D + h_ * HD + 16 * ks + 8 * hi)); } while (0)
    if (item < total) { l = find_list(pre, item); glds_half(F, l >> 7, (l >> 5) & 3, l & 31, 0, 0); SPARSE_FETCH_ENT(l, item); SPARSE_FETCH_Q(l); ATT_WAIT_BAR(); }
    while (item < total) {
        const int b = l >> 7, kvh = (l >> 5) & 3, n = l & 31;
        const int t = (int)(ent >> 3), h = 2 * kvh + (int)((ent >> 2) & 1u), slot = (int)(ent & 3u);
        const unsigned mrow = (unsigned)(b * SEQ + t);
        glds_half(F, b, kvh, n, 1, 1);
        AttState st; attn_init(st);
        const int qpos = t - n * BLK;
        const LAS float* BT = (const LAS float*)(F.lds + BT_OFF);
        const float cb = BT[h * 128 + 127];
        const bool far = __all(qpos - 255 >= 127);
        if (far) {
#pragma unroll 1
            for (int kt = 0; kt < 2; ++kt) attn_tile<0>(F, st, qf, kbase, vbase, kt, qpos, h * 128, cb);
        } else {
#pragma unroll 1
            for (int kt = 0; kt < 2; ++kt) attn_tile<1>(F, st, qf, kbase, vbase, kt, qpos, h * 128, cb);
        }
        ATT_WAIT_BAR();
        const int item2 = item + F.G; int l2 = 0; const bool more = item2 < total;
        if (more) { l2 = find_list(pre, item2); glds_half(F, l2 >> 7, (l2 >> 5) & 3, l2 & 31, 0, 0); SPARSE_FETCH_ENT(l2, item2); }
        if (far) {
#pragma unroll 1
            for (int kt = 2; kt < 4; ++kt) attn_tile<0>(F, st, qf, kbase, vbase, kt, qpos, h * 128, cb);
        } else {
#pragma unroll 1
            for (int kt = 2; kt < 4; ++kt) attn_tile<1>(F, st, qf, kbase, vbase, kt, qpos, h * 128, cb);
        }
        if (more) { SPARSE_FETCH_Q(l2); }
        asm volatile("s_waitcnt vmcnt(8)" ::: "memory");
        __builtin_amdgcn_s_barrier(); asm volatile("" ::: "memory");
        const float lt = st.l + __shfl_xor(st.l, 32); const float inv = 1.0f / lt;
        {
            const unsigned prow = (mrow * NH + h) * 3 + slot;
            store_row_fp8(st.o, inv, (unsigned char*)OP + (size_t)prow * HD, hi);
            if (hi == 0) ML[prow] = (f32x2){st.m, lt};
        }
        item = item2; l = l2;
    }
#undef SPARSE_FETCH_ENT
#undef SPARSE_FETCH_Q
    ATT_WAIT_BAR();
}
__device__ __forceinline__ void p_attn_own(Frame& F) {
    const bf16* QB = (const bf16*)((unsigned char*)F.out + DO_QB); bf16* OB = (bf16*)((unsigned char*)F.out + DO_QB);
    const bf16* OP = (const bf16*)(F.ws + WS_OP); const f32x2* ML = (const f32x2*)(F.ws + WS_ML);
    build_bias_table(F);
    int kbase, vbase; attn_lane_offsets(F.lane, kbase, vbase);
    const int hi = F.lane >> 5;
    for (int item = F.bid; item < BATCH * NKV * NB; item += F.G) {
        const int kvh = item % NKV, j = (item / NKV) % NB, b = item / (NKV * NB);
        glds_half(F, b, kvh, j, 0, 0); glds_half(F, b, kvh, j, 1, 1);
        ATT_WAIT_BAR();
#pragma unroll 1
        for (int task = 0; task < 2; ++task) {
            const int h = 2 * kvh + task, qg = task ? 7 - F.wave : F.wave;
            const int qpos = qg * 32 + (F.lane & 31), t = j * BLK + qpos;
            const unsigned mrow = (unsigned)(b * SEQ + t);
            bf16x8 qf[8];
#pragma unroll
            for (int ks = 0; ks < 8; ++ks) qf[ks] = *(const bf16x8*)(QB + (mrow * D + h * HD + 16 * ks + 8 * hi));
            AttState st; attn_init(st);
            const int ntile = (qg >> 1) + 1;
#pragma unroll 1
            for (int kt = 0; kt < ntile; ++kt) attn_tile<2>(F, st, qf, kbase, vbase, kt, qpos, h * 128, 0.f);
            const float lo = st.l + __shfl_xor(st.l, 32);
            const int nvalid = j < 3 ? j : 3;
            const unsigned prow = (mrow * NH + h) * 3;
            f32x2 ml[3]; float mxx = st.m;
#pragma unroll
            for (int s = 0; s < 3; ++s) { ml[s] = (f32x2){-1.0e30f, 0.f}; if (s < nvalid) { ml[s] = ML[prow + s]; mxx = fmaxf(mxx, ml[s].x); } }
            const float co = fexp2(st.m - mxx); float den = co * lo;
#pragma unroll
            for (int db = 0; db < 4; ++db) st.o[db] = st.o[db] * co;
#pragma unroll
            for (int s = 0; s < 3; ++s) if (s < nvalid) { const float cs = ml[s].y * fexp2(ml[s].x - mxx); den += cs;
                addrow_fp8(st.o, cs, (const unsigned char*)OP + (size_t)(prow + s) * HD, hi); }
            const float inv = 1.0f / den;
            bf16* ob = F.dry ? (bf16*)(F.ws + WS_LIST) + ((mrow & 8191u) * D + h * HD) : OB + (mrow * D + h * HD);
            store_row16(st.o, inv, ob, hi);
        }
        ATT_WAIT_BAR();
    }
}

__global__ void __launch_bounds__(512, 2) yoco_fwd(Args args) {
    extern __shared__ __attribute__((aligned(16))) unsigned char lds_raw[];
    Frame F;
    F.lds = (LAS unsigned char*)lds_raw;
    F.tid = threadIdx.x; F.lane = F.tid & 63; F.wave = __builtin_amdgcn_readfirstlane(F.tid >> 6); F.G = gridDim.x;
    F.out = args.out; F.ws = args.ws; F.kp = (const CAS unsigned char*)__builtin_amdgcn_kernarg_segment_ptr();
    unsigned char* ws = args.ws;
    for (int u = F.tid; u < (LDS_BYTES - LDSCTL_OFF) / 4; u += 512) ((LAS unsigned*)(F.lds + LDSCTL_OFF))[u] = 0u;
    __syncthreads();
    volatile LAS unsigned* MISC = (volatile LAS unsigned*)(F.lds + MISC_OFF);
    XcdBarrier bar; bar.bar = (unsigned*)(ws + WS_CTL) + CW_BAR; bar.x = 0; bar.st = nullptr;
    const int lo = args.ph_lo, hi = args.ph_hi;
    if (hi - lo > 1) bar = xcd_barrier_post((unsigned*)(ws + WS_CTL) + CW_BAR, MISC + 8);
#ifndef PHASE_MASK
#define PHASE_MASK 0xffffffffu
#endif
#define EN(k) (((PHASE_MASK) >> (k)) & 1u)
    for (int pid = lo; pid < hi; ++pid) {
      const int nrep = 1 + (int)((REPEAT_SET >> pid) & 1u);
      for (int rep = 0; rep < nrep; ++rep) {
        fresh_ids(F); ws = F.ws; F.dry = rep;
        const int cid = F.bid;
        float* MOD0 = (float*)(ws + WS_MOD0); float* MOD1 = (float*)(ws + WS_MOD1); float* KVMOD = (float*)(ws + WS_KVMOD);
        switch (pid) {
        case 0: if (EN(0)) { p_modgemv(F); } break;
        case 1: if (EN(1)) { p_weights(F, 0, F.bid * 8 + F.wave, F.G * 8); norm_mod_rows<1, false>(F, ARG_IN(F, I_X), ARG_IN(F, I_NMIX), MOD0, MOD0 + D, 6 * D, (bf16*)(ws + WS_H_L0), nullptr, nullptr, nullptr, 0, nullptr); } break;
        case 2: if (EN(2)) { pg8::Gemm g{(const bf16*)(ws + WS_H_L0), (const bf16*)(ws + WS_WIN), M, 2 * LW, D, D}; pg8::StaticOrder S; S.init(M, 2 * LW, F.G, cid);
                pg8::EpiInProj E{(bf16*)(ws + WS_Y), (bf16*)(ws + WS_XB)};
                pg8::gemm_phase<pg8::EpiInProj, pg8::StaticOrder, true>(F.lds + RING_OFF, g, S, E); p_weights_bubble(F, 1); } break;
        case 3: if (EN(3)) p_conv(F); break;
        case 4: if (EN(4)) { pg8::Gemm g{(const bf16*)(ws + WS_XC), (const bf16*)(ws + WS_WG), M, 2 * LW, LB, LW}; pg8::GatesOrder S{F.G, cid};
                pg8::EpiGates E{(const bf16*)(ws + WS_XC), (bf16*)(ws + WS_XB), (bf16*)(ws + WS_BB), ARG_IN(F, I_BGATES), ARG_IN(F, I_BGATES) + LW, (const float*)(ws + WS_C8)};
                pg8::gemm_phase<pg8::EpiGates, pg8::GatesOrder, true>(F.lds + RING_OFF, g, S, E); p_weights_bubble(F, 2); } break;
        case 5: if (EN(5)) p_scan1(F); break;
        case 6: if (EN(6)) p_scan_carry(F); break;
        case 7: if (EN(6)) p_scan2(F); break;
        case 8: case 18: if (EN(7)) { const int layer = pid == 18; float* MOD = layer ? MOD1 : MOD0;
                pg8::Gemm g; pg8::EpiResid E; pg8::StaticOrder S; S.init(M, D, F.G, cid);
                if (layer == 0) { g = pg8::Gemm{(const bf16*)(ws + WS_Y), (const bf16*)(ws + WS_WOUT), M, D, LW, LW}; E = pg8::EpiResid{ARG_IN(F, I_X), ws + WS_XS, MOD + 2 * D, 6 * D, 0, 1}; }
                else { g = pg8::Gemm{(const bf16*)((unsigned char*)F.out + DO_QB), (const bf16*)(ws + WS_WO), M, D, D, D}; E = pg8::EpiResid{ws + WS_XS, ws + WS_XS, MOD + 2 * D, 6 * D, 1, 1}; }
                pg8::gemm_phase<pg8::EpiResid, pg8::StaticOrder, true>(F.lds + RING_OFF, g, S, E); } break;
        case 9: case 19: if (EN(8)) { const int layer = pid == 19; float* MOD = layer ? MOD1 : MOD0;
                norm_mod_rows<1, true>(F, ws + WS_XS, ARG_IN(F, I_NFFN) + layer * D, MOD + 3 * D, MOD + 4 * D, 6 * D, (bf16*)(ws + (layer ? WS_H_F1 : WS_H_F0)), nullptr, nullptr, nullptr, 0, nullptr); } break;
        case 10: case 20: if (EN(9)) { const int layer = pid == 20;
                pg8::Gemm g{(const bf16*)(ws + (layer ? WS_H_F1 : WS_H_F0)), (const bf16*)(ws + (layer ? WS_WGU1 : WS_WGU0)), M, 2 * FF, D, D}; pg8::StaticOrder S; S.init(M, 2 * FF, F.G, cid);
                pg8::EpiSwiGLU E{(bf16*)(ws + (layer ? WS_HF1 : WS_HF0))};
                pg8::gemm_phase<pg8::EpiSwiGLU, pg8::StaticOrder, true>(F.lds + RING_OFF, g, S, E); } break;
        case 11: case 21: if (EN(10)) { const int layer = pid == 21; float* MOD = layer ? MOD1 : MOD0;
                pg8::Gemm g{(const bf16*)(ws + (layer ? WS_HF1 : WS_HF0)), (const bf16*)(ws + (layer ? WS_WD1 : WS_WD0)), M, D, FF, FF}; pg8::StaticOrder S; S.init(M, D, F.G, cid);
                pg8::EpiResid E{ws + WS_XS, layer ? (void*)F.out : (void*)(ws + WS_XS), MOD + 5 * D, 6 * D, 1, layer ? 0 : 1};
                pg8::gemm_phase<pg8::EpiResid, pg8::StaticOrder, true>(F.lds + RING_OFF, g, S, E); } break;
        case 12: if (EN(11)) norm_mod_rows<2, true>(F, ws + WS_XS, ARG_IN(F, I_KVNORM), KVMOD, KVMOD + D, 2 * D, (bf16*)(ws + WS_HKV), ARG_IN(F, I_NMIX) + D, MOD1, MOD1 + D, 6 * D, (bf16*)(ws + WS_H_L1)); break;
        case 13: if (EN(12)) {
                for (int g3 = 0; g3 < 3; ++g3) {
                    pg8::Gemm g; pg8::EpiPlain E; pg8::StaticOrder S;
                    if (g3 == 0) { g = pg8::Gemm{(const bf16*)(ws + WS_HKV), (const bf16*)(ws + WS_WKV), M, NKV * HD, D, D}; E = pg8::EpiPlain{(bf16*)((unsigned char*)F.out + DO_KB), NKV * HD, 1.0f}; S.init(M, NKV * HD, F.G, cid); }
                    else if (g3 == 1) { g = pg8::Gemm{(const bf16*)(ws + WS_WKV) + (size_t)(NKV * HD) * D, (const bf16*)(ws + WS_HKV), NKV * HD, M, D, D}; E = pg8::EpiPlain{(bf16*)((unsigned char*)F.out + DO_VT), M, 1.0f};
                        S.init(NKV * HD, M, F.G, F.G >= 256 ? (cid + 128) % F.G : cid); }
                    else { g = pg8::Gemm{(const bf16*)(ws + WS_H_L1), (const bf16*)(ws + WS_WQ), M, D, D, D}; E = pg8::EpiPlain{(bf16*)((unsigned char*)F.out + DO_QB), D, 0.08838834764831845f * LOG2E}; S.init(M, D, F.G, cid); }
                    pg8::gemm_phase<pg8::EpiPlain, pg8::StaticOrder, true>(F.lds + RING_OFF, g, S, E);
                } } break;
        case 14: if (EN(13)) p_kmean(F); break;
        case 15: if (EN(14)) p_gate(F); break;
        case 16: if (EN(15)) p_attn_sparse(F); break;
        case 17: if (EN(16)) p_attn_own(F); break;
        default: if (EN(22)) final_norm_rows(F, F.out, F.dry ? (float*)(ws + ACT) : F.out, ARG_IN(F, I_FNORM)); break;
        }
        if (pid + 1 < hi || rep + 1 < nrep) { bar.bar = (unsigned*)(ws + WS_CTL) + CW_BAR; xcd_barrier(bar); }
      }
    }
}
constexpr int N_PHASES = 23;

extern "C" void kernel_launch(void* const* d_in, const int* in_sizes, int n_in, void* d_out, int out_size, void* d_ws, size_t ws_size, hipStream_t stream) {
    static int grid = 0;
    if (grid == 0) {
        if (n_in != 24 || out_size != M * D || ws_size < WS_END) { fprintf(stderr, "kernel_launch: unexpected shapes (n_in %d out %d ws %zu)\n", n_in, out_size, ws_size); grid = -1; return; }
        int dev = 0, cus = 0;
        if (hipGetDevice(&dev) != hipSuccess || hipDeviceGetAttribute(&cus, hipDeviceAttributeMultiprocessorCount, dev) != hipSuccess) { grid = -1; return; }
        if (hipFuncSetAttribute((const void*)yoco_fwd, hipFuncAttributeMaxDynamicSharedMemorySize, LDS_BYTES) != hipSuccess) { fprintf(stderr, "kernel_launch: hipFuncSetAttribute failed\n"); grid = -1; return; }
        (void)hipGetLastError();
        grid = cus;
    }
    if (grid < 0) return;
    if (hipMemsetAsync((char*)d_ws + WS_CTL, 0, CTL_ZERO_BYTES, stream) != hipSuccess) return;
    Args a{};
    for (int i = 0; i < 24; ++i) a.in[i] = (const float*)d_in[i];
    a.out = (float*)d_out; a.ws = (unsigned char*)d_ws;
#if MK_N_LAUNCHES == 1
    a.ph_lo = 0; a.ph_hi = N_PHASES;
    hipLaunchKernelGGL(yoco_fwd, dim3(grid), dim3(512), LDS_BYTES, stream, a);
#else
    for (int p = 0; p < N_PHASES; ++p) { a.ph_lo = p; a.ph_hi = p + 1; hipLaunchKernelGGL(yoco_fwd, dim3(grid), dim3(512), LDS_BYTES, stream, a); }
#endif
}
```

Before: 1.168 ms.

## Fuse conv, scan pass, key means and residual norms into GEMM epilogues; split tail tiles

Several phases are folded into neighbouring GEMM epilogues. The causal conv moves into the in-projection epilogue via a row permutation and DPP lane shifts. The first scan pass's per-chunk carries are computed in the gates epilogue. Key block means come from the K projection epilogue, and the residual-plus-RMSNorm steps are fused into the output and down-projection GEMMs using cross-tile row-sum exchange. The SwiGLU GEMM also gains a tail-split schedule that runs half-K units for the last partial wave. Together these remove separate passes and grid barriers, at the cost of added epilogue register pressure, seam fix-up logic and cross-workgroup synchronisation.

```diff
diff --git a/kernel.hip b/kernel.hip
--- a/kernel.hip
+++ b/kernel.hip
@@ -41,22 +41,32 @@
 __host__ __device__ __forceinline__ void stage_rc(int b, int& R, int& C) { const int st = b / 1024, sb = b % 1024, swz = sb ^ (((sb >> 9) & 1) << 5); R = (st >> 1) * 16 + swz / 64; C = (st & 1) * 32 + (swz % 64) / 2; }
 __host__ __device__ __forceinline__ int perm32(int rho) { const int n = rho >> 4, i = rho & 15; return 8 * (i >> 2) + 4 * n + (i & 3); }
 
-struct Unit { int pm, pn, acol; };
+struct Unit { int pm, pn, acol, half; };
 struct Gemm { const bf16* A; const bf16* Bt; int M, N, K, lda; };
 
 struct StaticOrder {
     int nM, nN, nwg, G, c;
     __device__ void init(int M_, int N_, int G_, int c_) { nM = M_ / BM; nN = N_ / BM; nwg = nM * nN; G = G_; c = c_; }
+    __device__ void map(int L, Unit& u) const {
+        int wgid = L; { const int q = nwg / NXCD, r = nwg % NXCD, xcd = wgid % NXCD, off = wgid / NXCD; wgid = (xcd < r ? xcd * (q + 1) : r * (q + 1) + (xcd - r) * q) + off; }
+        const int nig = WGM * nN, gid = wgid / nig, fm = gid * WGM, gsz = (nM - fm) < WGM ? (nM - fm) : WGM;
+        u.pm = fm + ((wgid % nig) % gsz); u.pn = (wgid % nig) / gsz; u.acol = 0; u.half = 0;
+    }
+    __device__ bool next(int i, Unit& u) const { const long L = (long)i * G + c; if (L >= nwg) return false; map((int)L, u); return true; }
+};
+struct TailSplitOrder {
+    StaticOrder S; int full, split;
+    __device__ void init(int M_, int N_, int G_, int c_) { S.init(M_, N_, G_, c_); full = S.nwg / G_; const int rem = S.nwg - full * G_; split = (full >= 1 && rem > 0 && 2 * rem == G_ && (G_ % (2 * NXCD)) == 0) ? 1 : 0; }
     __device__ bool next(int i, Unit& u) const {
-        const long L = (long)i * G + c; if (L >= nwg) return false;
-        int wgid = (int)L; { const int q = nwg / NXCD, r = nwg % NXCD, xcd = wgid % NXCD, off = wgid / NXCD; wgid = (xcd < r ? xcd * (q + 1) : r * (q + 1) + (xcd - r) * q) + off; }
-        const int nig = WGM * nN, gid = wgid / nig, fm = gid * WGM, gsz = (nM - fm) < WGM ? (nM - fm) : WGM;
-        u.pm = fm + ((wgid % nig) % gsz); u.pn = (wgid % nig) / gsz; u.acol = 0; return true;
+        if (!split || i < full) return S.next(i, u);
+        if (i > full) return false;
+        const int xcd = S.c % NXCD, idx = S.c / NXCD;
+        S.map(full * S.G + (idx >> 1) * NXCD + xcd, u); u.half = 1 + (idx & 1); return true;
     }
 };
 struct GatesOrder {
     int G, c;
-    __device__ bool next(int i, Unit& u) const { const int L = i * G + c; if (L >= 640) return false; u.pm = L / 10; u.pn = L - 10 * u.pm; u.acol = (u.pn >> 1) * 256; return true; }
+    __device__ bool next(int i, Unit& u) const { const int L = i * G + c; if (L >= 640) return false; u.pm = L / 10; u.pn = L - 10 * u.pm; u.acol = (u.pn >> 1) * 256; u.half = 0; return true; }
 };
 
 template <class Epi, class Sched, bool ALIGN_EPI>
@@ -68,10 +78,11 @@
     unsigned voffA[2], voffB[2];
 #pragma unroll
     for (int i = 0; i < 2; ++i) { int R, C; stage_rc(tid * 16 + i * 8192, R, C); const int Rb = Epi::PERM ? ((R & ~31) + perm32(R & 31)) : R;
-        voffA[i] = (unsigned)(R * lda + C) * 2u; voffB[i] = (unsigned)(Rb * K + C) * 2u; }
+        const int Ra = Epi::AROWPERM ? (8 * (16 * (R >> 6) + (R & 15)) + ((R >> 4) & 3)) : R;
+        voffA[i] = (unsigned)(Ra * lda + C) * 2u; voffB[i] = (unsigned)(Rb * K + C) * 2u; }
     const size_t kstep = (size_t)(BK * 2);
-    const size_t hsA = (size_t)HALF * lda * 2, hsB = (size_t)HALF * K * 2;
-    const size_t tsA = 2 * hsA, tsB = 2 * hsB;
+    const size_t hsA = (size_t)(Epi::AROWPERM ? 4 : HALF) * lda * 2, hsB = (size_t)HALF * K * 2;
+    const size_t tsA = (size_t)BM * lda * 2, tsB = 2 * hsB;
     const unsigned ldsw = (unsigned)wid * 1024u;
     const int aoff = lds_byte(wr * 64 + fr, fq * 8), boff = lds_byte(wc * 32 + fr, fq * 8);
 #define PG8_SA(b, h) (((b) * 2 + (h)) * HTB)
@@ -98,7 +109,8 @@
 #pragma unroll
                 for (int n = 0; n < 2; ++n) acc[a][b][m][n] = (f32x4){0.f, 0.f, 0.f, 0.f};
     bf16x8 At[4][2], B0[2][2], B1[2][2];
-    const char* cA = (const char*)g.A + (size_t)cur.pm * tsA + (size_t)cur.acol * 2; const char* cB = (const char*)g.Bt + (size_t)cur.pn * tsB;
+    const char* cA = (const char*)g.A + (size_t)cur.pm * tsA + (size_t)cur.acol * 2 + (cur.half == 2 ? hsA : (size_t)0); const char* cB = (const char*)g.Bt + (size_t)cur.pn * tsB;
+    bool fullu = cur.half == 0;
     PG8_STAGE(PG8_SB(0, 0), cB, voffB); PG8_STAGE(PG8_SB(0, 1), cB + hsB, voffB); PG8_STAGE(PG8_SA(0, 0), cA, voffA); PG8_STAGE(PG8_SA(0, 1), cA + hsA, voffA);
     if (wr == 1) PG8_BAR;
     PG8_WAIT_V(2); PG8_BAR;
@@ -106,7 +118,8 @@
     PG8_WAIT_V(6); PG8_BAR;
     for (;;) {
         const bool has_next = S.next(ui + 1, nxt);
-        const char* nA = has_next ? (const char*)g.A + (size_t)nxt.pm * tsA + (size_t)nxt.acol * 2 : cA; const char* nB = has_next ? (const char*)g.Bt + (size_t)nxt.pn * tsB : cB;
+        const char* nA = has_next ? (const char*)g.A + (size_t)nxt.pm * tsA + (size_t)nxt.acol * 2 + (nxt.half == 2 ? hsA : (size_t)0) : cA; const char* nB = has_next ? (const char*)g.Bt + (size_t)nxt.pn * tsB : cB;
+        if (fullu) {
         for (int t = 0; t < nt; t += 2) {
             const bool last = (t == nt - 2);
             const char* a1 = cA + (size_t)(t + 1) * kstep;
@@ -121,8 +134,23 @@
             PG8_LDA(At, 1, 1); PG8_STAGE(PG8_SB(1, 0), b3, voffB); PG8_STAGE(PG8_SB(1, 1), b3 + hsB, voffB); PG8_STAGE(PG8_SA(1, 0), a3, voffA);
             PG8_WAIT_V(8); PG8_WAIT_L(0); PG8_BAR; PG8_MMA(1, 0, At, B0); PG8_MMA(1, 1, At, B1); PG8_BAR; PG8_SCHED;
         }
+        } else {
+        for (int t = 0; t < nt; t += 2) {
+            const bool last = (t == nt - 2);
+            const char* a2 = last ? nA : cA + (size_t)(t + 2) * kstep; const char* b2 = last ? nB : cB + (size_t)(t + 2) * kstep;
+            const char* a3 = a2 + kstep; const char* b3 = b2 + kstep;
+            PG8_LDB(B0, 0, 0); PG8_LDB(B1, 0, 1); PG8_SCHED; PG8_LDA(At, 0, 0);
+            PG8_WAIT_V(6); PG8_WAIT_L(0); PG8_BAR; PG8_MMA(0, 0, At, B0); PG8_MMA(0, 1, At, B1); PG8_BAR; PG8_SCHED;
+            PG8_STAGE(PG8_SB(0, 0), b2, voffB); PG8_STAGE(PG8_SB(0, 1), b2 + hsB, voffB); PG8_STAGE(PG8_SA(0, 0), a2, voffA);
+            PG8_WAIT_V(6); PG8_BAR; PG8_BAR; PG8_SCHED;
+            PG8_LDB(B0, 1, 0); PG8_LDB(B1, 1, 1); PG8_SCHED; PG8_LDA(At, 1, 0);
+            PG8_WAIT_V(6); PG8_WAIT_L(0); PG8_BAR; PG8_MMA(0, 0, At, B0); PG8_MMA(0, 1, At, B1); PG8_BAR; PG8_SCHED;
+            PG8_STAGE(PG8_SB(1, 0), b3, voffB); PG8_STAGE(PG8_SB(1, 1), b3 + hsB, voffB); PG8_STAGE(PG8_SA(1, 0), a3, voffA);
+            PG8_WAIT_V(6); PG8_BAR; PG8_BAR; PG8_SCHED;
+        }
+        }
         if constexpr (ALIGN_EPI) { if (wr == 0) PG8_BAR; }
-        E(acc, cur, wr, wc, fr, fq);
+        if constexpr (!Epi::AFTER_DRAIN) E(acc, cur, wr, wc, fr, fq);
         if (!has_next) break;
 #pragma unroll
         for (int a = 0; a < 2; ++a)
@@ -132,12 +160,13 @@
                 for (int m = 0; m < 4; ++m)
 #pragma unroll
                     for (int n = 0; n < 2; ++n) acc[a][b][m][n] = (f32x4){0.f, 0.f, 0.f, 0.f};
-        cur = nxt; cA = nA; cB = nB; ++ui;
+        cur = nxt; cA = nA; cB = nB; ++ui; fullu = cur.half == 0;
         if constexpr (ALIGN_EPI) { if (wr == 1) PG8_BAR; }
     }
     PG8_WAIT_V(0);
     if constexpr (!ALIGN_EPI) { if (wr == 0) PG8_BAR; }
     PG8_BAR;
+    if constexpr (Epi::AFTER_DRAIN) E.fused(acc, cur, wr, wc, fr, fq, lds, wid, lane);
 #undef PG8_SA
 #undef PG8_SB
 #undef PG8_STAGE
@@ -153,8 +182,8 @@
 typedef f32x4 AccT[2][2][4][2];
 
 struct EpiPlain {
-    static constexpr bool PERM = true;
-    bf16* O; int ldc; float scale;
+    static constexpr bool PERM = true, AFTER_DRAIN = false, AROWPERM = false;
+    bf16* O; int ldc; float scale; float* KMP;
     __device__ __forceinline__ void operator()(const AccT& acc, const Unit& u, int wr, int wc, int fr, int fq) const {
         const int row0 = u.pm * BM + wr * 64 + fr, col0 = u.pn * BM + wc * 32 + 8 * fq;
 #pragma unroll
@@ -165,6 +194,19 @@
                 for (int bj = 0; bj < 2; ++bj) { const f32x4 v0 = acc[ai][bj][m][0] * scale, v1 = acc[ai][bj][m][1] * scale;
                     u32x4 w; w.x = pk2(v0[0], v0[1]); w.y = pk2(v0[2], v0[3]); w.z = pk2(v1[0], v1[1]); w.w = pk2(v1[2], v1[3]);
                     *(u32x4*)(rowp + bj * HALF) = w; } }
+        if (KMP) {
+#pragma unroll
+            for (int bj = 0; bj < 2; ++bj)
+#pragma unroll
+                for (int n = 0; n < 2; ++n) { f32x4 t = (f32x4){0.f, 0.f, 0.f, 0.f};
+#pragma unroll
+                    for (int ai = 0; ai < 2; ++ai)
+#pragma unroll
+                        for (int m = 0; m < 4; ++m) t = t + acc[ai][bj][m][n];
+#pragma unroll
+                    for (int j = 0; j < 4; ++j) { float v = t[j]; v += __shfl_xor(v, 1); v += __shfl_xor(v, 2); v += __shfl_xor(v, 4); v += __shfl_xor(v, 8); t[j] = v * (1.0f / BLK); }
+                    if (fr == 0) *(f32x4*)(KMP + ((size_t)(wr * (M / BM) + u.pm) * (NKV * HD) + col0 + bj * HALF + 4 * n)) = t; }
+        }
     }
 };
 __device__ __forceinline__ float gelu_tanh(float v) {
@@ -172,7 +214,7 @@
     return v * frcp(1.0f + fexp2(-u2 * LOG2E));
 }
 struct EpiInProj {
-    static constexpr bool PERM = true;
+    static constexpr bool PERM = true, AFTER_DRAIN = false, AROWPERM = false;
     bf16* Y; bf16* XB;
     __device__ __forceinline__ void operator()(const AccT& acc, const Unit& u, int wr, int wc, int fr, int fq) const {
         const int row0 = u.pm * BM + wr * 64 + fr; int colt = u.pn * BM; const bool isy = colt < LW; bf16* base = isy ? Y : XB; if (!isy) colt -= LW;
@@ -190,41 +232,111 @@
                     *(u32x4*)(rowp + bj * HALF) = w; } }
     }
 };
+
+__device__ __forceinline__ float dpp_prev_lane(float v) { return __int_as_float(__builtin_amdgcn_update_dpp(0, __float_as_int(v), 0x111  , 0xf, 0xf, false)); }
+struct EpiInProjConv {
+    static constexpr bool PERM = true, AFTER_DRAIN = false, AROWPERM = true;
+    bf16* Y; bf16* XC; bf16* RAWS; const float* cw; const float* cb;
+    __device__ __forceinline__ void operator()(const AccT& acc, const Unit& u, int wr, int wc, int fr, int fq) const {
+        const int t0 = u.pm * BM + 8 * (16 * wr + fr); int colt = u.pn * BM; const bool isy = colt < LW;
+        if (isy) {
+            const int col0 = colt + wc * 32 + 8 * fq;
+#pragma unroll
+            for (int ai = 0; ai < 2; ++ai)
+#pragma unroll
+                for (int m = 0; m < 4; ++m) { bf16* rowp = Y + (size_t)(t0 + 4 * ai + m) * LW + col0;
+#pragma unroll
+                    for (int bj = 0; bj < 2; ++bj) { f32x4 v0 = acc[ai][bj][m][0], v1 = acc[ai][bj][m][1];
+#pragma unroll
+                        for (int j = 0; j < 4; ++j) { v0[j] = gelu_tanh(v0[j]); v1[j] = gelu_tanh(v1[j]); }
+                        u32x4 w; w.x = pk2(v0[0], v0[1]); w.y = pk2(v0[2], v0[3]); w.z = pk2(v1[0], v1[1]); w.w = pk2(v1[2], v1[3]);
+                        *(u32x4*)(rowp + bj * HALF) = w; } }
+            return;
+        }
+        colt -= LW;
+#pragma unroll
+        for (int bj = 0; bj < 2; ++bj) {
+            const int ch0 = colt + bj * HALF + wc * 32 + 8 * fq;
+            f32x4 w0[2], w1[2], w2[2], w3[2], bb[2];
+#pragma unroll
+            for (int n = 0; n < 2; ++n) { w0[n] = *(const f32x4*)(cw + ch0 + 4 * n); w1[n] = *(const f32x4*)(cw + LW + ch0 + 4 * n); w2[n] = *(const f32x4*)(cw + 2 * LW + ch0 + 4 * n); w3[n] = *(const f32x4*)(cw + 3 * LW + ch0 + 4 * n); bb[n] = *(const f32x4*)(cb + ch0 + 4 * n); }
+            f32x4 p5[2], p6[2], p7[2];
+#pragma unroll
+            for (int n = 0; n < 2; ++n)
+#pragma unroll
+                for (int e = 0; e < 4; ++e) { p5[n][e] = dpp_prev_lane(acc[1][bj][1][n][e]); p6[n][e] = dpp_prev_lane(acc[1][bj][2][n][e]); p7[n][e] = dpp_prev_lane(acc[1][bj][3][n][e]); }
+#pragma unroll
+            for (int j = 0; j < 8; ++j) {
+                f32x4 o[2];
+#pragma unroll
+                for (int n = 0; n < 2; ++n) {
+                    const f32x4 x0 = acc[j >> 2][bj][j & 3][n];
+                    const f32x4 xm1 = j >= 1 ? acc[(j - 1) >> 2][bj][(j - 1) & 3][n] : p7[n];
+                    const f32x4 xm2 = j >= 2 ? acc[(j - 2) >> 2][bj][(j - 2) & 3][n] : (j == 1 ? p7[n] : p6[n]);
+                    const f32x4 xm3 = j >= 3 ? acc[(j - 3) >> 2][bj][(j - 3) & 3][n] : (j == 2 ? p7[n] : (j == 1 ? p6[n] : p5[n]));
+                    o[n] = bb[n] + w0[n] * xm3 + w1[n] * xm2 + w2[n] * xm1 + w3[n] * x0; }
+                if (j >= 3 || fr != 0) { u32x4 w; w.x = pk2(o[0][0], o[0][1]); w.y = pk2(o[0][2], o[0][3]); w.z = pk2(o[1][0], o[1][1]); w.w = pk2(o[1][2], o[1][3]);
+                    *(u32x4*)(XC + (size_t)(t0 + j) * LW + ch0) = w; }
+                if ((j < 3 && fr == 0) || (j >= 5 && fr == 15)) { const f32x4 r0 = acc[j >> 2][bj][j & 3][0], r1 = acc[j >> 2][bj][j & 3][1];
+                    u32x4 w; w.x = pk2(r0[0], r0[1]); w.y = pk2(r0[2], r0[3]); w.z = pk2(r1[0], r1[1]); w.w = pk2(r1[2], r1[3]);
+                    *(u32x4*)(RAWS + (size_t)((u.pm * 2 + wr) * 6 + (j < 3 ? j : j - 2)) * LW + ch0) = w; }
+            }
+        }
+    }
+};
 struct EpiGates {
-    static constexpr bool PERM = true;
-    const bf16* XC; bf16* LA; bf16* BBo; const float* bgr; const float* bgi; const float* c8;
+    static constexpr bool PERM = true, AFTER_DRAIN = false, AROWPERM = true;
+    const bf16* XC; bf16* LA; bf16* BBo; const float* bgr; const float* bgi; const float* c8; float* SA; float* SB;
     __device__ __forceinline__ void operator()(const AccT& acc, const Unit& u, int wr, int wc, int fr, int fq) const {
-        const int row0 = u.pm * BM + wr * 64 + fr; const int ch0 = (u.pn >> 1) * 256 + (u.pn & 1) * 128 + wc * 32 + 8 * fq;
+        const int t0 = u.pm * BM + 8 * (16 * wr + fr); const int ch0 = (u.pn >> 1) * 256 + (u.pn & 1) * 128 + wc * 32 + 8 * fq;
         float br[8], bi[8], cc[8];
 #pragma unroll
         for (int j = 0; j < 8; ++j) { br[j] = -LOG2E * bgr[ch0 + j]; bi[j] = -LOG2E * bgi[ch0 + j]; cc[j] = c8[ch0 + j]; }
+        float A[8], B[8];
+#pragma unroll
+        for (int e = 0; e < 8; ++e) { A[e] = 1.0f; B[e] = 0.0f; }
 #pragma unroll
         for (int ai = 0; ai < 2; ++ai)
 #pragma unroll
-            for (int m = 0; m < 4; ++m) { const size_t off = (size_t)(row0 + ai * HALF + m * 16) * LW + ch0;
+            for (int m = 0; m < 4; ++m) { const size_t off = (size_t)(t0 + 4 * ai + m) * LW + ch0;
                 float xc[8]; unpack8(*(const u32x4*)(XC + off), xc);
-                float la[8], bb[8];
+                float la[8], ig[8];
 #pragma unroll
                 for (int n = 0; n < 2; ++n)
 #pragma unroll
                     for (int j = 0; j < 4; ++j) { const int e = 4 * n + j;
-                        const float r = frcp(1.0f + fexp2(acc[ai][0][m][n][j] * (-LOG2E) + br[e])), ig = frcp(1.0f + fexp2(acc[ai][1][m][n][j] * (-LOG2E) + bi[e]));
-                        const float l = -cc[e] * r; const float a2 = fexp2((2.0f * LOG2E) * l);
-                        la[e] = l; bb[e] = __builtin_sqrtf(1.0f - a2) * (ig * xc[e]); }
-                u32x4 w; w.x = pk2(la[0], la[1]); w.y = pk2(la[2], la[3]); w.z = pk2(la[4], la[5]); w.w = pk2(la[6], la[7]);
-                *(u32x4*)(LA + off) = w;
-                w.x = pk2(bb[0], bb[1]); w.y = pk2(bb[2], bb[3]); w.z = pk2(bb[4], bb[5]); w.w = pk2(bb[6], bb[7]);
-                *(u32x4*)(BBo + off) = w;
+                        const float r = frcp(1.0f + fexp2(acc[ai][0][m][n][j] * (-LOG2E) + br[e])); ig[e] = frcp(1.0f + fexp2(acc[ai][1][m][n][j] * (-LOG2E) + bi[e]));
+                        la[e] = -cc[e] * r; }
+                u32x4 wl; wl.x = pk2(la[0], la[1]); wl.y = pk2(la[2], la[3]); wl.z = pk2(la[4], la[5]); wl.w = pk2(la[6], la[7]);
+                *(u32x4*)(LA + off) = wl;
+                float lr[8]; unpack8(wl, lr);
+                float av[8], bb[8];
+#pragma unroll
+                for (int e = 0; e < 8; ++e) { av[e] = fexp2(LOG2E * lr[e]); bb[e] = __builtin_amdgcn_sqrtf(1.0f - av[e] * av[e]) * (ig[e] * xc[e]); }
+                u32x4 wb; wb.x = pk2(bb[0], bb[1]); wb.y = pk2(bb[2], bb[3]); wb.z = pk2(bb[4], bb[5]); wb.w = pk2(bb[6], bb[7]);
+                *(u32x4*)(BBo + off) = wb;
+                float bq[8]; unpack8(wb, bq);
+#pragma unroll
+                for (int e = 0; e < 8; ++e) { B[e] = av[e] * B[e] + bq[e]; A[e] *= av[e]; }
                 asm volatile("" ::: "memory"); }
+#pragma unroll
+        for (int e = 0; e < 8; ++e) {
+            float Ap = __int_as_float(__builtin_amdgcn_update_dpp(0, __float_as_int(A[e]), 0x111, 0xf, 0xf, false)), Bp = __int_as_float(__builtin_amdgcn_update_dpp(0, __float_as_int(B[e]), 0x111, 0xf, 0xf, false));
+            B[e] = A[e] * Bp + B[e]; A[e] = Ap * A[e];
+            Ap = __int_as_float(__builtin_amdgcn_update_dpp(0, __float_as_int(A[e]), 0x112, 0xf, 0xf, false)); Bp = __int_as_float(__builtin_amdgcn_update_dpp(0, __float_as_int(B[e]), 0x112, 0xf, 0xf, false));
+            B[e] = A[e] * Bp + B[e]; A[e] = Ap * A[e]; }
+        if ((fr & 3) == 3) { const size_t so = (size_t)(u.pm * 8 + wr * 4 + (fr >> 2)) * LW + ch0;
+            *(f32x4*)(SA + so) = (f32x4){A[0], A[1], A[2], A[3]}; *(f32x4*)(SA + so + 4) = (f32x4){A[4], A[5], A[6], A[7]};
+            *(f32x4*)(SB + so) = (f32x4){B[0], B[1], B[2], B[3]}; *(f32x4*)(SB + so + 4) = (f32x4){B[4], B[5], B[6], B[7]}; }
     }
 };
 struct EpiSwiGLU {
-    static constexpr bool PERM = true;
+    static constexpr bool PERM = true, AFTER_DRAIN = false, AROWPERM = false;
     bf16* HF;
     __device__ __forceinline__ void operator()(const AccT& acc, const Unit& u, int wr, int wc, int fr, int fq) const {
-        const int row0 = u.pm * BM + wr * 64 + fr, col0 = u.pn * HALF + wc * 32 + 8 * fq;
-#pragma unroll
-        for (int ai = 0; ai < 2; ++ai)
+        const int row0 = u.pm * BM + (u.half == 2 ? HALF : 0) + wr * 64 + fr, col0 = u.pn * HALF + wc * 32 + 8 * fq;
+#pragma unroll
+        for (int ai = 0; ai < 2; ++ai) { if (ai == 1 && u.half) break;
 #pragma unroll
             for (int m = 0; m < 4; ++m) { float o[8];
 #pragma unroll
@@ -232,11 +344,11 @@
 #pragma unroll
                     for (int j = 0; j < 4; ++j) { const float gt = acc[ai][0][m][n][j], up = acc[ai][1][m][n][j]; o[4 * n + j] = gt * frcp(1.0f + fexp2(-gt * LOG2E)) * up; }
                 u32x4 w; w.x = pk2(o[0], o[1]); w.y = pk2(o[2], o[3]); w.z = pk2(o[4], o[5]); w.w = pk2(o[6], o[7]);
-                *(u32x4*)(HF + (size_t)(row0 + ai * HALF + m * 16) * FF + col0) = w; }
+                *(u32x4*)(HF + (size_t)(row0 + ai * HALF + m * 16) * FF + col0) = w; } }
     }
 };
 struct EpiResid {
-    static constexpr bool PERM = true;
+    static constexpr bool PERM = true, AFTER_DRAIN = false, AROWPERM = false;
     const void* resid; void* out; const float* gv; int gstride; int rbf, obf;
     __device__ __forceinline__ void operator()(const AccT& acc, const Unit& u, int wr, int wc, int fr, int fq) const {
         const int row0 = u.pm * BM + wr * 64 + fr, col0 = u.pn * BM + wc * 32 + 8 * fq; const float* gp = gv + (size_t)(u.pm >> 5) * gstride + col0;
@@ -258,11 +370,111 @@
                     else { *(f32x4*)((float*)out + o) = x0; *(f32x4*)((float*)out + o + 4) = x1; } } }
     }
 };
+
+struct RowSumSq {
+    unsigned long long* xbuf;
+    unsigned* cnt;
+    unsigned* tmo;
+    __device__ __forceinline__ bool run(const AccT& v, const Unit& u, int wr, int wc, int fr, int fq, LAS unsigned char* lds, int wid, int lane) const {
+        LAS float* P = (LAS float*)lds;
+        LAS float* S = (LAS float*)(lds + 8192);
+        LAS unsigned* flag = (LAS unsigned*)(lds + 8192 + 2048);
+#pragma unroll
+        for (int ai = 0; ai < 2; ++ai)
+#pragma unroll
+            for (int m = 0; m < 4; ++m) { float q = 0.f;
+#pragma unroll
+                for (int bj = 0; bj < 2; ++bj)
+#pragma unroll
+                    for (int n = 0; n < 2; ++n) { const f32x4 x = v[ai][bj][m][n]; q += (x[0] * x[0] + x[1] * x[1]) + (x[2] * x[2] + x[3] * x[3]); }
+                q += __shfl_xor(q, 16); q += __shfl_xor(q, 32);
+                if (fq == 0) P[(ai * HALF + wr * 64 + m * 16 + fr) * 4 + wc] = q; }
+        asm volatile("s_waitcnt lgkmcnt(0)" ::: "memory"); __builtin_amdgcn_s_barrier(); asm volatile("" ::: "memory");
+        const int row = wid * 32 + (lane & 31);
+        unsigned* xs = (unsigned*)xbuf;
+        if (lane < 32) { const float t = (P[row * 4 + 0] + P[row * 4 + 1]) + (P[row * 4 + 2] + P[row * 4 + 3]);
+            __hip_atomic_store(xs + ((unsigned)(u.pm * BM + row) * 4u + (unsigned)u.pn), __float_as_uint(t) | 0x80000000u, __ATOMIC_RELAXED, __HIP_MEMORY_SCOPE_AGENT); }
+        float q = 0.f; bool dead = false;
+#pragma nounroll
+        for (unsigned sp = 0;; ++sp) {
+            bool ok = true;
+            if (lane < 32) { const unsigned long long* sl = (const unsigned long long*)(xs + (unsigned)(u.pm * BM + row) * 4u);
+                const unsigned long long a01 = __hip_atomic_load(sl, __ATOMIC_RELAXED, __HIP_MEMORY_SCOPE_AGENT), a23 = __hip_atomic_load(sl + 1, __ATOMIC_RELAXED, __HIP_MEMORY_SCOPE_AGENT);
+                const unsigned w0 = (unsigned)a01, w1 = (unsigned)(a01 >> 32), w2 = (unsigned)a23, w3 = (unsigned)(a23 >> 32);
+                ok = ((w0 & w1 & w2 & w3) >> 31) != 0u;
+                q = (__uint_as_float(w0 & 0x7fffffffu) + __uint_as_float(w1 & 0x7fffffffu)) + (__uint_as_float(w2 & 0x7fffffffu) + __uint_as_float(w3 & 0x7fffffffu)); }
+            if (__all(ok)) break;
+            if (sp > 20000u) { if (lane == 0) __hip_atomic_store(tmo, 1u, __ATOMIC_RELAXED, __HIP_MEMORY_SCOPE_AGENT); dead = true; break; }
+            __builtin_amdgcn_s_sleep(1);
+        }
+        const bool bad = false;
+        if (lane < 32) S[row] = dead ? __builtin_nanf("") : 1.0f / sqrtf(q * (1.0f / D) + RMS_EPS);
+        asm volatile("s_waitcnt lgkmcnt(0)" ::: "memory"); __builtin_amdgcn_s_barrier(); asm volatile("" ::: "memory");
+        return bad;
+    }
+};
+struct EpiResidNorm {
+    static constexpr bool PERM = true, AFTER_DRAIN = true, AROWPERM = false;
+    const void* resid; int rbf; bf16* XS; const float* gv; int gstride; RowSumSq st;
+    int final_; float* OUT;
+    int nout; bf16* H0; const float* g0; const float* sh0; const float* sc0; int bs0; bf16* H1; const float* g1; const float* sh1; const float* sc1; int bs1;
+    __device__ __forceinline__ void fused(AccT& acc, const Unit& u, int wr, int wc, int fr, int fq, LAS unsigned char* lds, int wid, int lane) const {
+        const int row0 = u.pm * BM + wr * 64 + fr, col0 = u.pn * BM + wc * 32 + 8 * fq, b = u.pm >> 5; const float* gp = gv + (size_t)b * gstride + col0;
+#pragma unroll
+        for (int bj = 0; bj < 2; ++bj) { const f32x4 ga = *(const f32x4*)(gp + bj * HALF), gb = *(const f32x4*)(gp + bj * HALF + 4);
+#define ERN_APPLY(q_, r0_, r1_) do { const int ai = (q_) >> 2, m = (q_) & 3; const size_t o = (size_t)(row0 + ai * HALF + m * 16) * D + col0 + bj * HALF; \
+                const f32x4 x0 = (r0_) + ga * acc[ai][bj][m][0], x1 = (r1_) + gb * acc[ai][bj][m][1]; acc[ai][bj][m][0] = x0; acc[ai][bj][m][1] = x1; \
+                if (!final_) { u32x4 w; w.x = pk2(x0[0], x0[1]); w.y = pk2(x0[2], x0[3]); w.z = pk2(x1[0], x1[1]); w.w = pk2(x1[2], x1[3]); *(u32x4*)(XS + o) = w; } } while (0)
+            if (rbf) {
+                u32x4 rw[8];
+#pragma unroll
+                for (int q = 0; q < 8; ++q) rw[q] = *(const u32x4*)((const bf16*)resid + ((size_t)(row0 + (q >> 2) * HALF + (q & 3) * 16) * D + col0 + bj * HALF));
+#pragma unroll
+                for (int q = 0; q < 8; ++q) { const u32x4 w = rw[q]; const f32x4 r0 = (f32x4){bflo(w.x), bfhi(w.x), bflo(w.y), bfhi(w.y)}, r1 = (f32x4){bflo(w.z), bfhi(w.z), bflo(w.w), bfhi(w.w)}; ERN_APPLY(q, r0, r1); }
+            } else {
+#pragma unroll
+                for (int hq = 0; hq < 2; ++hq) { f32x4 ra[4], rb[4];
+#pragma unroll
+                    for (int k = 0; k < 4; ++k) { const int q = 4 * hq + k; const size_t o = (size_t)(row0 + (q >> 2) * HALF + (q & 3) * 16) * D + col0 + bj * HALF;
+                        ra[k] = __builtin_nontemporal_load((const f32x4*)((const float*)resid + o)); rb[k] = __builtin_nontemporal_load((const f32x4*)((const float*)resid + o + 4)); }
+#pragma unroll
+                    for (int k = 0; k < 4; ++k) ERN_APPLY(4 * hq + k, ra[k], rb[k]); }
+            }
+#undef ERN_APPLY
+        }
+        __builtin_amdgcn_sched_barrier(0);
+        f32x4 KA[2], KB[2], SA_[2], SB_[2];
+#pragma unroll
+        for (int bj = 0; bj < 2; ++bj) { const int c = col0 + bj * HALF;
+            f32x4 ka = *(const f32x4*)(g0 + c), kb = *(const f32x4*)(g0 + c + 4), sa = (f32x4){0.f, 0.f, 0.f, 0.f}, sb = sa;
+            if (!final_) { ka = ka * (*(const f32x4*)(sc0 + (size_t)b * bs0 + c) + 1.0f); kb = kb * (*(const f32x4*)(sc0 + (size_t)b * bs0 + c + 4) + 1.0f); sa = *(const f32x4*)(sh0 + (size_t)b * bs0 + c); sb = *(const f32x4*)(sh0 + (size_t)b * bs0 + c + 4); }
+            KA[bj] = ka; KB[bj] = kb; SA_[bj] = sa; SB_[bj] = sb; }
+        const bool bad = st.run(acc, u, wr, wc, fr, fq, lds, wid, lane);
+        const LAS float* S = (const LAS float*)(lds + 8192);
+        const float qnan = __builtin_nanf("");
+#pragma unroll
+        for (int bj = 0; bj < 2; ++bj) { const int c = col0 + bj * HALF;
+            const f32x4 ka = KA[bj], kb = KB[bj], sa = SA_[bj], sb = SB_[bj]; f32x4 la, lb, ta, tb;
+            if (nout == 2) { la = *(const f32x4*)(g1 + c) * (*(const f32x4*)(sc1 + (size_t)b * bs1 + c) + 1.0f); lb = *(const f32x4*)(g1 + c + 4) * (*(const f32x4*)(sc1 + (size_t)b * bs1 + c + 4) + 1.0f);
+                             ta = *(const f32x4*)(sh1 + (size_t)b * bs1 + c); tb = *(const f32x4*)(sh1 + (size_t)b * bs1 + c + 4); }
+#pragma unroll
+            for (int ai = 0; ai < 2; ++ai)
+#pragma unroll
+                for (int m = 0; m < 4; ++m) { const int r = ai * HALF + wr * 64 + m * 16 + fr; const float rs = bad ? qnan : S[r]; const size_t o = (size_t)(u.pm * BM + r) * D + c;
+                    const f32x4 x0 = acc[ai][bj][m][0] * rs, x1 = acc[ai][bj][m][1] * rs;
+                    if (final_) { __builtin_nontemporal_store(x0 * ka, (f32x4*)(OUT + o)); __builtin_nontemporal_store(x1 * kb, (f32x4*)(OUT + o + 4)); }
+                    else { const f32x4 y0 = x0 * ka + sa, y1 = x1 * kb + sb; u32x4 w; w.x = pk2(y0[0], y0[1]); w.y = pk2(y0[2], y0[3]); w.z = pk2(y1[0], y1[1]); w.w = pk2(y1[2], y1[3]); *(u32x4*)(H0 + o) = w;
+                        if (nout == 2) { const f32x4 z0 = x0 * la + ta, z1 = x1 * lb + tb; u32x4 w2; w2.x = pk2(z0[0], z0[1]); w2.y = pk2(z0[2], z0[3]); w2.z = pk2(z1[0], z1[1]); w2.w = pk2(z1[2], z1[3]); *(u32x4*)(H1 + o) = w2; } } } }
+    }
+};
 }
 
 constexpr size_t MiB = 1u << 20;
-constexpr size_t WS_CTL = 0, CTL_ZERO_BYTES = 1 * MiB;
-constexpr int CW_TMO = 0, CW_BAR = 4096, CW_LCNT = 16384;
+constexpr size_t WS_CTL = 0, CTL_ZERO_BYTES = 4 * MiB;
+constexpr int CW_TMO = 0, CW_TMO_X = 2, CW_BAR = 4096, CW_LCNT = 16384, CW_SEAM = 32768;
+constexpr size_t WS_RAWS = 5 * MiB;
+constexpr size_t WS_KMP = 4 * MiB;
+constexpr size_t WS_XCHG = 2 * MiB;
 constexpr size_t WS_MOD0 = 1 * MiB, WS_MOD1 = WS_MOD0 + 65536, WS_KVMOD = WS_MOD1 + 65536, WS_C8 = WS_KVMOD + 32768, WS_KM = WS_C8 + 8192;
 constexpr size_t WS_SA = 250 * MiB, WS_SB = 253 * MiB;
 constexpr size_t WS_ML = 5 * MiB;
@@ -274,7 +486,7 @@
 constexpr size_t WS_XS = 224 * MiB;
 constexpr size_t DO_QB = 0, DO_KB = 32 * MiB, DO_VT = 48 * MiB;
 constexpr size_t WS_LIST = ACT, WS_OP = ACT + 16 * MiB;
-constexpr size_t WS_HKV = ACT + 16 * MiB, WS_H_L1 = ACT + 48 * MiB;
+constexpr size_t WS_HKV = ACT, WS_H_L1 = 178 * MiB;
 constexpr size_t WS_H_F1 = ACT + 112 * MiB, WS_HF1 = ACT;
 constexpr size_t WS_END = 256 * MiB;
 constexpr int LIST_CAP = 16384;
@@ -552,6 +764,36 @@
         }
     }
 }
+__device__ __forceinline__ void fixup_conv_rows(Frame& F) {
+    const bf16* RAWS = (const bf16*)(F.ws + WS_RAWS); bf16* XC = (bf16*)(F.ws + WS_XC);
+    const float* cw = ARG_IN(F, I_CONVW); const float* cb = ARG_IN(F, I_CONVB);
+    for (int L = F.bid; L < 640; L += F.G) {
+        const int pm = L / 10, h = (L - 10 * pm) >> 1;
+        if (F.tid < 192) {
+            const int wr = F.tid / 96, j = (F.tid / 32) % 3, ch = 256 * h + 8 * (F.tid & 31);
+            const int seg = pm * 2 + wr; const bool first = (pm % (SEQ / 256) == 0) && wr == 0;
+            float xs[6][8];
+#pragma unroll
+            for (int k = 0; k < 3; ++k) {
+                if (first) {
+#pragma unroll
+                    for (int e = 0; e < 8; ++e) xs[k][e] = 0.f;
+                } else unpack8(*(const u32x4*)(RAWS + (size_t)((seg - 1) * 6 + 3 + k) * LW + ch), xs[k]);
+                unpack8(*(const u32x4*)(RAWS + (size_t)(seg * 6 + k) * LW + ch), xs[3 + k]); }
+            float o[8];
+#pragma unroll
+            for (int e = 0; e < 8; ++e) o[e] = cb[ch + e];
+#pragma unroll
+            for (int jj = 0; jj < 3; ++jj) if (jj == j) {
+#pragma unroll
+                for (int e = 0; e < 8; ++e) o[e] += cw[ch + e] * xs[jj][e] + cw[LW + ch + e] * xs[jj + 1][e] + cw[2 * LW + ch + e] * xs[jj + 2][e] + cw[3 * LW + ch + e] * xs[jj + 3][e]; }
+            u32x4 w; w.x = pk2(o[0], o[1]); w.y = pk2(o[2], o[3]); w.z = pk2(o[4], o[5]); w.w = pk2(o[6], o[7]);
+            *(u32x4*)(XC + (size_t)(pm * 256 + wr * 128 + j) * LW + ch) = w;
+        }
+    }
+    asm volatile("s_waitcnt vmcnt(0)" ::: "memory");
+    __syncthreads();
+}
 constexpr int SCH = 32, NCH = SEQ / SCH, CG = LW / 8;
 __device__ __forceinline__ void p_scan1(Frame& F) {
     const u32x4* LA = (const u32x4*)(F.ws + WS_XB); const u32x4* BB = (const u32x4*)(F.ws + WS_BB);
@@ -662,15 +904,13 @@
     const float nv1 = c0 ? v0 : (c1 ? g : v1); const int ni1 = c0 ? i0 : (c1 ? n : i1);
     v0 = c0 ? g : v0; i0 = c0 ? n : i0; v1 = nv1; i1 = ni1; v2 = nv2; i2 = ni2;
 }
-__device__ __forceinline__ void gate_group(const bf16* QB, const bf16x8 (&kh)[8], const bf16x8 (&kl)[8], LAS int* cntl, int b, int tg, int h, int kvh, int li, int hi, int own,
+__device__ __forceinline__ void gate_group(const bf16x8 (&qf)[8], const bf16x8 (&kh)[8], const bf16x8 (&kl)[8], LAS int* cntl, int kvh, int hi, int own,
                                            int& s0, int& s1, int& s2, int& p0, int& p1, int& p2) {
-    const int t = tg + li;
-    const bf16* qp = QB + (size_t)(b * SEQ + t) * D + h * HD + 8 * hi;
     f32x16 acc;
 #pragma unroll
     for (int r = 0; r < 16; ++r) acc[r] = 0.f;
 #pragma unroll
-    for (int ks = 0; ks < 8; ++ks) { const bf16x8 qf = *(const bf16x8*)(qp + 16 * ks); acc = MFMA32(kh[ks], qf, acc); acc = MFMA32(kl[ks], qf, acc); }
+    for (int ks = 0; ks < 8; ++ks) { acc = MFMA32(kh[ks], qf[ks], acc); acc = MFMA32(kl[ks], qf[ks], acc); }
     int i0 = -1, i1 = -1, i2 = -1; float v0 = -3.0e38f, v1 = -3.0e38f, v2 = -3.0e38f;
 #pragma unroll
     for (int r = 0; r < 16; ++r) { const int n = (r & 3) + 8 * (r >> 2) + 4 * hi; top3_insert(n < own ? acc[r] : -3.0e38f, n, v0, v1, v2, i0, i1, i2); }
@@ -687,7 +927,7 @@
     }
 }
 __device__ __forceinline__ void p_gate(Frame& F) {
-    const bf16* QB = (const bf16*)((unsigned char*)F.out + DO_QB); const float* KM = (const float*)(F.ws + WS_KM);
+    const bf16* QB = (const bf16*)((unsigned char*)F.out + DO_QB); const float* KM = (const float*)(F.ws + WS_KMP);
     unsigned* LIST = (unsigned*)(F.ws + (F.dry ? WS_OP : WS_LIST)); unsigned* gcnt = (unsigned*)(F.ws + WS_CTL) + CW_LCNT + (F.dry ? 256 : 0);
     LAS int* cntl = (LAS int*)(F.lds + RING_OFF);
     const int h = F.wave, kvh = h >> 1, li = F.lane & 31, hi = F.lane >> 5;
@@ -695,16 +935,27 @@
         const int b = tile / (SEQ / 64), t0 = (tile % (SEQ / 64)) * 64, own = t0 / BLK;
         if (F.tid < 256) cntl[F.tid] = 0;
         __syncthreads();
+        const bf16* qpa = QB + (size_t)(b * SEQ + t0 + li) * D + h * HD + 8 * hi;
+        bf16x8 qa[8], qb[8];
+#pragma unroll
+        for (int ks = 0; ks < 8; ++ks) qa[ks] = *(const bf16x8*)(qpa + 16 * ks);
+#pragma unroll
+        for (int ks = 0; ks < 8; ++ks) qb[ks] = *(const bf16x8*)(qpa + (size_t)32 * D + 16 * ks);
         bf16x8 kh[8], kl[8];
-        { const float* kmp = KM + ((size_t)((b * NKV + kvh) * NB + li)) * HD + 8 * hi;
-#pragma unroll
-          for (int ks = 0; ks < 8; ++ks) { const f32x4 a = *(const f32x4*)(kmp + 16 * ks), c = *(const f32x4*)(kmp + 16 * ks + 4);
-              u32x4 wh; wh.x = pk2(a.x, a.y); wh.y = pk2(a.z, a.w); wh.z = pk2(c.x, c.y); wh.w = pk2(c.z, c.w);
-              u32x4 wl; wl.x = pk2(a.x - bflo(wh.x), a.y - bfhi(wh.x)); wl.y = pk2(a.z - bflo(wh.y), a.w - bfhi(wh.y)); wl.z = pk2(c.x - bflo(wh.z), c.y - bfhi(wh.z)); wl.w = pk2(c.z - bflo(wh.w), c.w - bfhi(wh.w));
-              kh[ks] = __builtin_bit_cast(bf16x8, wh); kl[ks] = __builtin_bit_cast(bf16x8, wl); } }
+        { const float* kmp = KM + ((size_t)(b * NB + li)) * (NKV * HD) + kvh * HD + 8 * hi; const float* kmq = kmp + (size_t)(M / 256) * (NKV * HD);
+#pragma unroll
+          for (int kq = 0; kq < 2; ++kq) {
+              f32x4 pa[4], pb[4], pc[4], pd[4];
+#pragma unroll
+              for (int k = 0; k < 4; ++k) { const int ks = 4 * kq + k; pa[k] = *(const f32x4*)(kmp + 16 * ks); pb[k] = *(const f32x4*)(kmq + 16 * ks); pc[k] = *(const f32x4*)(kmp + 16 * ks + 4); pd[k] = *(const f32x4*)(kmq + 16 * ks + 4); }
+#pragma unroll
+              for (int k = 0; k < 4; ++k) { const int ks = 4 * kq + k; const f32x4 a = pa[k] + pb[k], c = pc[k] + pd[k];
+                  u32x4 wh; wh.x = pk2(a.x, a.y); wh.y = pk2(a.z, a.w); wh.z = pk2(c.x, c.y); wh.w = pk2(c.z, c.w);
+                  u32x4 wl; wl.x = pk2(a.x - bflo(wh.x), a.y - bfhi(wh.x)); wl.y = pk2(a.z - bflo(wh.y), a.w - bfhi(wh.y)); wl.z = pk2(c.x - bflo(wh.z), c.y - bfhi(wh.z)); wl.w = pk2(c.z - bflo(wh.w), c.w - bfhi(wh.w));
+                  kh[ks] = __builtin_bit_cast(bf16x8, wh); kl[ks] = __builtin_bit_cast(bf16x8, wl); } } }
         int sa0, sa1, sa2, pa0, pa1, pa2, sb0, sb1, sb2, pb0, pb1, pb2;
-        gate_group(QB, kh, kl, cntl, b, t0, h, kvh, li, hi, own, sa0, sa1, sa2, pa0, pa1, pa2);
-        gate_group(QB, kh, kl, cntl, b, t0 + 32, h, kvh, li, hi, own, sb0, sb1, sb2, pb0, pb1, pb2);
+        gate_group(qa, kh, kl, cntl, kvh, hi, own, sa0, sa1, sa2, pa0, pa1, pa2);
+        gate_group(qb, kh, kl, cntl, kvh, hi, own, sb0, sb1, sb2, pb0, pb1, pb2);
         __syncthreads();
         if (F.tid < 128) { const int c = cntl[F.tid]; int base = 0; if (c > 0) base = (int)atomicAdd(&gcnt[b * 128 + F.tid], (unsigned)c); cntl[128 + F.tid] = base; }
         __syncthreads();
@@ -762,15 +1013,23 @@
     }
     float mx = -1.0e30f;
 #pragma unroll
-    for (int sub = 0; sub < 2; ++sub)
-#pragma unroll
-        for (int r = 0; r < 16; ++r) { const int key = 64 * kt + 32 * sub + (r & 7) + 8 * hi + 16 * (r >> 3);
-            float v = s[sub][r];
-            if (MODE == 0) v += cb;
-            else { const int dist = qpos - key; const int idx = dist < 0 ? 0 : (dist > 127 ? 127 : dist); v += BT[idx]; if (MODE == 2 && dist < 0) v = -1.0e30f; }
-            s[sub][r] = v; mx = fmaxf(mx, v); }
+    for (int sub = 0; sub < 2; ++sub) {
+        if (MODE == 0) {
+#pragma unroll
+            for (int r = 0; r < 16; ++r) { const float v = s[sub][r] + cb; s[sub][r] = v; mx = fmaxf(mx, v); }
+        } else {
+            float bt[16];
+#pragma unroll
+            for (int r = 0; r < 16; ++r) { const int dist = qpos - (64 * kt + 32 * sub + (r & 7) + 8 * hi + 16 * (r >> 3)); const int idx = dist < 0 ? 0 : (dist > 127 ? 127 : dist); bt[r] = BT[idx]; }
+            asm volatile("s_waitcnt lgkmcnt(0)" ::: "memory");
+#pragma unroll
+            for (int r = 0; r < 16; ++r) { const int dist = qpos - (64 * kt + 32 * sub + (r & 7) + 8 * hi + 16 * (r >> 3));
+                float v = s[sub][r] + bt[r]; if (MODE == 2 && dist < 0) v = -1.0e30f;
+                s[sub][r] = v; mx = fmaxf(mx, v); }
+        }
+    }
     mx = fmaxf(mx, __shfl_xor(mx, 32));
-    if (__any(mx > st.m)) {
+    if (__any(mx > st.m + 8.0f)) {
         const float mnew = fmaxf(st.m, mx), alpha = fexp2(st.m - mnew);
         st.m = mnew; st.l *= alpha;
 #pragma unroll
@@ -795,6 +1054,79 @@
     }
     st.l += ls;
 }
+#define ATT_SGB(mask, n) __builtin_amdgcn_sched_group_barrier(mask, n, 0)
+__device__ __forceinline__ void att_qk(Frame& F, f32x16& s, const bf16x8 (&qf)[8], const int kbase, const int j) {
+    const LAS unsigned char* hb = F.lds + RING_OFF + (j >> 2) * HBUF + (j & 3) * (32 * 256);
+    int kb = kbase; asm volatile("" : "+v"(kb));
+    f32x16 a;
+#pragma unroll
+    for (int r = 0; r < 16; ++r) a[r] = 0.f;
+#define ATT_KF(ks_) (*(const LAS bf16x8*)(hb + (kb ^ ((ks_) << 5))))
+    bf16x8 f0 = ATT_KF(0), f1 = ATT_KF(1), f2;
+    f2 = ATT_KF(2); a = MFMA32(f0, qf[0], a);
+    f0 = ATT_KF(3); a = MFMA32(f1, qf[1], a);
+    f1 = ATT_KF(4); a = MFMA32(f2, qf[2], a);
+    f2 = ATT_KF(5); a = MFMA32(f0, qf[3], a);
+    f0 = ATT_KF(6); a = MFMA32(f1, qf[4], a);
+    f1 = ATT_KF(7); a = MFMA32(f2, qf[5], a);
+    a = MFMA32(f0, qf[6], a);
+    a = MFMA32(f1, qf[7], a);
+#undef ATT_KF
+    s = a;
+}
+template <int MODE>
+__device__ __forceinline__ float att_bias_max(Frame& F, f32x16& s, const int j, int qh, int hbase, float cb) {
+    const LAS float* BT = (const LAS float*)(F.lds + BT_OFF) + hbase;
+    float mx = -1.0e30f;
+    if (MODE != 0) {
+        float bt[16];
+#pragma unroll
+        for (int r = 0; r < 16; ++r) { const int dist = qh - (32 * j + (r & 7) + 16 * (r >> 3)); const int idx = dist < 0 ? 0 : (dist > 127 ? 127 : dist); bt[r] = BT[idx]; }
+        asm volatile("s_waitcnt lgkmcnt(0)" ::: "memory");
+#pragma unroll
+        for (int r = 0; r < 16; ++r) { const float v = s[r] + bt[r]; s[r] = v; mx = fmaxf(mx, v); }
+    } else {
+#pragma unroll
+        for (int r = 0; r < 16; ++r) mx = fmaxf(mx, s[r]);
+    }
+    if (MODE == 0) mx += cb;
+    return fmaxf(mx, __shfl_xor(mx, 32));
+}
+__device__ __forceinline__ void att_rescale(AttState& st, float mx) {
+    if (__any(mx > st.m + 8.0f)) {
+        const float mnew = fmaxf(st.m, mx), alpha = fexp2(st.m - mnew);
+        st.m = mnew; st.l *= alpha;
+#pragma unroll
+        for (int db = 0; db < 4; ++db) st.o[db] = st.o[db] * alpha;
+    }
+}
+__device__ __forceinline__ float att_finish(const f32x16& s, float mref, bf16x8 (&pf)[2]) {
+    float ls = 0.f;
+#pragma unroll
+    for (int sh = 0; sh < 2; ++sh) { float p[8];
+#pragma unroll
+        for (int e = 0; e < 8; ++e) { p[e] = fexp2(s[8 * sh + e] - mref); ls += p[e]; }
+        u32x4 w; w.x = pk2(p[0], p[1]); w.y = pk2(p[2], p[3]); w.z = pk2(p[4], p[5]); w.w = pk2(p[6], p[7]);
+        pf[sh] = __builtin_bit_cast(bf16x8, w); }
+    return ls;
+}
+__device__ __forceinline__ void att_pv(Frame& F, f32x16 (&o)[4], const bf16x8 (&pf)[2], const int vbase, const int j) {
+    const LAS unsigned char* hb = F.lds + RING_OFF + (j >> 2) * HBUF + 32768;
+    int vb = vbase; asm volatile("" : "+v"(vb));
+    const int v0 = vb ^ (((j & 3) * 2 + 0) << 5), v1 = vb ^ (((j & 3) * 2 + 1) << 5);
+#define ATT_VF(i_) (*(const LAS bf16x8*)(hb + (((i_) & 1) ? v1 : v0) + ((i_) >> 1) * 32 * 256))
+    bf16x8 f0 = ATT_VF(0), f1 = ATT_VF(1), f2;
+    f2 = ATT_VF(2); o[0] = MFMA32(f0, pf[0], o[0]);
+    f0 = ATT_VF(3); o[0] = MFMA32(f1, pf[1], o[0]);
+    f1 = ATT_VF(4); o[1] = MFMA32(f2, pf[0], o[1]);
+    f2 = ATT_VF(5); o[1] = MFMA32(f0, pf[1], o[1]);
+    f0 = ATT_VF(6); o[2] = MFMA32(f1, pf[0], o[2]);
+    f1 = ATT_VF(7); o[2] = MFMA32(f2, pf[1], o[2]);
+    o[3] = MFMA32(f0, pf[0], o[3]);
+    o[3] = MFMA32(f1, pf[1], o[3]);
+#undef ATT_VF
+}
+#define ATT_IL(nd, nv) do { _Pragma("unroll") for (int i_ = 0; i_ < 8; ++i_) { ATT_SGB(0x008, 1); ATT_SGB(0x100, nd); ATT_SGB(0x002, nv); } } while (0)
 __device__ __forceinline__ void attn_lane_offsets(int lane, int& kbase, int& vbase) {
     const int i = lane & 31, hi = lane >> 5;
     const int pi = (i & ~12) | ((i & 8) >> 1) | ((i & 4) << 1);
@@ -830,7 +1162,7 @@
             o[db][4 * g + 4] += cs * bflo(r0[1]); o[db][4 * g + 5] += cs * bfhi(r0[1]); o[db][4 * g + 6] += cs * bflo(r1[1]); o[db][4 * g + 7] += cs * bfhi(r1[1]); }
 }
 __device__ __forceinline__ unsigned pk4_fp8(float a, float b, float c, float d) { unsigned w = 0; w = __builtin_amdgcn_cvt_pk_fp8_f32(a, b, w, false); w = __builtin_amdgcn_cvt_pk_fp8_f32(c, d, w, true); return w; }
-__device__ __forceinline__ void store_row_fp8(const f32x16 (&o)[4], float scale, unsigned char* rowp, int hi) {
+__device__ __forceinline__ void store_row_fp8(const f32x16 (&o)[4], float scale, unsigned char* base, unsigned off) {
 #pragma unroll
     for (int db = 0; db < 4; ++db) {
         unsigned W[4];
@@ -839,7 +1171,7 @@
         const auto r0 = __builtin_amdgcn_permlane32_swap(W[0], W[2], false, false);
         const auto r1 = __builtin_amdgcn_permlane32_swap(W[1], W[3], false, false);
         u32x4 w; w.x = r0[0]; w.y = r0[1]; w.z = r1[0]; w.w = r1[1];
-        *(u32x4*)(rowp + 32 * db + 16 * hi) = w; }
+        *(u32x4*)(base + (off + 32u * db)) = w; }
 }
 __device__ __forceinline__ void addrow_fp8(f32x16 (&o)[4], float cs, const unsigned char* rowp, int hi) {
 #pragma unroll
@@ -866,58 +1198,83 @@
     LAS int* pre = (LAS int*)(F.lds + PRE_OFF);
     LAS int* cnts = pre + 264;
     build_bias_table(F);
-    if (F.tid < 256) { const int c = (int)__hip_atomic_load(gcnt + F.tid, RLX_AGENT); cnts[F.tid] = c; pre[F.tid + 1] = (c + 255) >> 8; }
+    int pv = 0;
+    if (F.tid < 256) { const int c = (int)__hip_atomic_load(gcnt + F.tid, RLX_AGENT); cnts[F.tid] = c; pv = (c + 255) >> 8; }
+#pragma unroll
+    for (int d = 1; d < 64; d <<= 1) { const int t = __shfl_up(pv, d); if (F.lane >= d) pv += t; }
+    LAS int* wtot = pre + 528;
+    if (F.lane == 63 && F.wave < 4) wtot[F.wave] = pv;
     __syncthreads();
-    if (F.tid == 0) { int s = 0; pre[0] = 0; for (int i = 1; i <= 256; ++i) { s += pre[i]; pre[i] = s; } }
+    if (F.tid < 256) { int off = 0;
+#pragma unroll
+        for (int w = 0; w < 3; ++w) if (w < F.wave) off += wtot[w];
+        pre[F.tid + 1] = pv + off; }
+    if (F.tid == 0) pre[0] = 0;
     __syncthreads();
     const int total = (F.dry && DRY_VARIANT == 3) ? 0 : pre[256];
     int kbase, vbase; attn_lane_offsets(F.lane, kbase, vbase);
     const int hi = F.lane >> 5;
-    int item = F.bid;
+    int item = (F.G % pg8::NXCD) == 0 ? (F.bid % pg8::NXCD) * (F.G / pg8::NXCD) + F.bid / pg8::NXCD : F.bid;
+    LAS int* litem = pre + 536;
+    if (F.tid < 16) { const int ik = item + F.tid * F.G; int lo = 0, hi2 = 256;
+#pragma unroll
+        for (int it = 0; it < 8; ++it) { const int mid = (lo + hi2) >> 1; if (pre[mid] <= ik) lo = mid; else hi2 = mid; }
+        litem[F.tid] = ik < total ? lo : 0; }
+    __syncthreads();
+    int kround = 0;
     int l = 0;
     unsigned ent = 0; bf16x8 qf[8]; bool valid = false;
 #define SPARSE_FETCH_ENT(l_, item_) do { const int chunk_ = (item_) - pre[l_]; const int cnt_ = cnts[l_]; const int ri_ = chunk_ * 256 + F.wave * 32 + (F.lane & 31); \
         ent = LIST[(size_t)(l_) * LIST_CAP + (ri_ < cnt_ ? ri_ : cnt_ - 1)]; } while (0)
 #define SPARSE_FETCH_Q(l_) do { const int t_ = (int)(ent >> 3), h_ = 2 * (((l_) >> 5) & 3) + (int)((ent >> 2) & 1u); const unsigned mrow_ = (unsigned)(((l_) >> 7) * SEQ + t_); \
         _Pragma("unroll") for (int ks = 0; ks < 8; ++ks) qf[ks] = *(const bf16x8*)(QB + (mrow_ * D + h_ * HD + 16 * ks + 8 * hi)); } while (0)
-    if (item < total) { l = find_list(pre, item); glds_half(F, l >> 7, (l >> 5) & 3, l & 31, 0, 0); SPARSE_FETCH_ENT(l, item); SPARSE_FETCH_Q(l); ATT_WAIT_BAR(); }
+    if (item < total) { l = __builtin_amdgcn_readfirstlane(litem[0]); glds_half(F, l >> 7, (l >> 5) & 3, l & 31, 0, 0); SPARSE_FETCH_ENT(l, item); SPARSE_FETCH_Q(l); ATT_WAIT_BAR(); }
     while (item < total) {
         const int b = l >> 7, kvh = (l >> 5) & 3, n = l & 31;
         const int t = (int)(ent >> 3), h = 2 * kvh + (int)((ent >> 2) & 1u), slot = (int)(ent & 3u);
         const unsigned mrow = (unsigned)(b * SEQ + t);
         glds_half(F, b, kvh, n, 1, 1);
+        const int item2 = item + F.G; int l2 = 0; const bool more = item2 < total;
+        if (more) { l2 = __builtin_amdgcn_readfirstlane(litem[(kround + 1) & 15]); SPARSE_FETCH_ENT(l2, item2); }
         AttState st; attn_init(st);
         const int qpos = t - n * BLK;
         const LAS float* BT = (const LAS float*)(F.lds + BT_OFF);
         const float cb = BT[h * 128 + 127];
         const bool far = __all(qpos - 255 >= 127);
-        if (far) {
-#pragma unroll 1
-            for (int kt = 0; kt < 2; ++kt) attn_tile<0>(F, st, qf, kbase, vbase, kt, qpos, h * 128, cb);
-        } else {
-#pragma unroll 1
-            for (int kt = 0; kt < 2; ++kt) attn_tile<1>(F, st, qf, kbase, vbase, kt, qpos, h * 128, cb);
-        }
-        ATT_WAIT_BAR();
-        const int item2 = item + F.G; int l2 = 0; const bool more = item2 < total;
-        if (more) { l2 = find_list(pre, item2); glds_half(F, l2 >> 7, (l2 >> 5) & 3, l2 & 31, 0, 0); SPARSE_FETCH_ENT(l2, item2); }
-        if (far) {
-#pragma unroll 1
-            for (int kt = 2; kt < 4; ++kt) attn_tile<0>(F, st, qf, kbase, vbase, kt, qpos, h * 128, cb);
-        } else {
-#pragma unroll 1
-            for (int kt = 2; kt < 4; ++kt) attn_tile<1>(F, st, qf, kbase, vbase, kt, qpos, h * 128, cb);
-        }
-        if (more) { SPARSE_FETCH_Q(l2); }
+        int hiq = F.lane >> 5; asm volatile("" : "+v"(hiq)); const int qh = qpos - 8 * hiq;
+#define SPARSE_IL_A(MODE) do { if ((MODE) == 0) { ATT_SGB(0x100, 2); _Pragma("unroll") for (int i_ = 0; i_ < 8; ++i_) { ATT_SGB(0x008, 1); ATT_SGB(0x002, 7); ATT_SGB(0x100, 1); } } } while (0)
+#define SPARSE_IL_B(MODE) do { if ((MODE) == 0) { ATT_SGB(0x100, 2); _Pragma("unroll") for (int i_ = 0; i_ < 8; ++i_) { ATT_SGB(0x008, 1); ATT_SGB(0x002, 3); ATT_SGB(0x100, 1); } } } while (0)
+#define SPARSE_STEP(MODE, j, sPrev, sCur) \
+        att_qk(F, sCur, qf, kbase, j); st.l += att_finish(sPrev, st.m - mo, pf); SPARSE_IL_A(MODE); \
+        att_pv(F, st.o, pf, vbase, (j) - 1); mx = att_bias_max<MODE>(F, sCur, j, qh, h * 128, cb); SPARSE_IL_B(MODE); att_rescale(st, mx);
+#define SPARSE_BODY(MODE) do { \
+        f32x16 sA, sB; bf16x8 pf[2]; float mx; const float mo = (MODE == 0) ? cb : 0.f; \
+        att_qk(F, sA, qf, kbase, 0); mx = att_bias_max<MODE>(F, sA, 0, qh, h * 128, cb); att_rescale(st, mx); \
+        SPARSE_STEP(MODE, 1, sA, sB) SPARSE_STEP(MODE, 2, sB, sA) SPARSE_STEP(MODE, 3, sA, sB) \
+        ATT_WAIT_BAR();                                               \
+        SPARSE_STEP(MODE, 4, sB, sA) \
+        asm volatile("s_waitcnt lgkmcnt(0)" ::: "memory"); __builtin_amdgcn_s_barrier(); asm volatile("" ::: "memory");        \
+        if (more) glds_half(F, l2 >> 7, (l2 >> 5) & 3, l2 & 31, 0, 0); \
+        SPARSE_STEP(MODE, 5, sA, sB) SPARSE_STEP(MODE, 6, sB, sA) \
+        att_qk(F, sB, qf, kbase, 7); st.l += att_finish(sA, st.m - mo, pf); SPARSE_IL_A(MODE); \
+        if (more) { SPARSE_FETCH_Q(l2); }                             \
+        att_pv(F, st.o, pf, vbase, 6); mx = att_bias_max<MODE>(F, sB, 7, qh, h * 128, cb); SPARSE_IL_B(MODE); att_rescale(st, mx); \
+        st.l += att_finish(sB, st.m - mo, pf); att_pv(F, st.o, pf, vbase, 7); } while (0)
+        if (far) SPARSE_BODY(0); else SPARSE_BODY(1);
+#undef SPARSE_STEP
+#undef SPARSE_BODY
+#undef SPARSE_IL_A
+#undef SPARSE_IL_B
         asm volatile("s_waitcnt vmcnt(8)" ::: "memory");
         __builtin_amdgcn_s_barrier(); asm volatile("" ::: "memory");
         const float lt = st.l + __shfl_xor(st.l, 32); const float inv = 1.0f / lt;
         {
             const unsigned prow = (mrow * NH + h) * 3 + slot;
-            store_row_fp8(st.o, inv, (unsigned char*)OP + (size_t)prow * HD, hi);
+            int hi2 = F.lane >> 5; asm volatile("" : "+v"(hi2));
+            store_row_fp8(st.o, inv, (unsigned char*)OP, prow * (unsigned)HD + 16u * (unsigned)hi2);
             if (hi == 0) ML[prow] = (f32x2){st.m, lt};
         }
-        item = item2; l = l2;
+        item = item2; l = l2; ++kround;
     }
 #undef SPARSE_FETCH_ENT
 #undef SPARSE_FETCH_Q
@@ -982,7 +1339,11 @@
 #define PHASE_MASK 0xffffffffu
 #endif
 #define EN(k) (((PHASE_MASK) >> (k)) & 1u)
+    const bool fused = gridDim.x == 256;
+    const int hi_eff = (fused && hi == 23) ? 22 : hi;
     for (int pid = lo; pid < hi; ++pid) {
+      if (pid == 3 || pid == 5 || pid == 14) continue;
+      if (fused && (pid == 9 || pid == 12 || pid == 19 || pid == 22)) continue;
       const int nrep = 1 + (int)((REPEAT_SET >> pid) & 1u);
       for (int rep = 0; rep < nrep; ++rep) {
         fresh_ids(F); ws = F.ws; F.dry = rep;
@@ -992,47 +1353,61 @@
         case 0: if (EN(0)) { p_modgemv(F); } break;
         case 1: if (EN(1)) { p_weights(F, 0, F.bid * 8 + F.wave, F.G * 8); norm_mod_rows<1, false>(F, ARG_IN(F, I_X), ARG_IN(F, I_NMIX), MOD0, MOD0 + D, 6 * D, (bf16*)(ws + WS_H_L0), nullptr, nullptr, nullptr, 0, nullptr); } break;
         case 2: if (EN(2)) { pg8::Gemm g{(const bf16*)(ws + WS_H_L0), (const bf16*)(ws + WS_WIN), M, 2 * LW, D, D}; pg8::StaticOrder S; S.init(M, 2 * LW, F.G, cid);
-                pg8::EpiInProj E{(bf16*)(ws + WS_Y), (bf16*)(ws + WS_XB)};
-                pg8::gemm_phase<pg8::EpiInProj, pg8::StaticOrder, true>(F.lds + RING_OFF, g, S, E); p_weights_bubble(F, 1); } break;
-        case 3: if (EN(3)) p_conv(F); break;
-        case 4: if (EN(4)) { pg8::Gemm g{(const bf16*)(ws + WS_XC), (const bf16*)(ws + WS_WG), M, 2 * LW, LB, LW}; pg8::GatesOrder S{F.G, cid};
-                pg8::EpiGates E{(const bf16*)(ws + WS_XC), (bf16*)(ws + WS_XB), (bf16*)(ws + WS_BB), ARG_IN(F, I_BGATES), ARG_IN(F, I_BGATES) + LW, (const float*)(ws + WS_C8)};
+                pg8::EpiInProjConv E{(bf16*)(ws + WS_Y), (bf16*)(ws + WS_XC), (bf16*)(ws + WS_RAWS), ARG_IN(F, I_CONVW), ARG_IN(F, I_CONVB)};
+                pg8::gemm_phase<pg8::EpiInProjConv, pg8::StaticOrder, true>(F.lds + RING_OFF, g, S, E); p_weights_bubble(F, 1); } break;
+        case 3: break;
+        case 4: if (EN(4)) { fixup_conv_rows(F);
+                pg8::Gemm g{(const bf16*)(ws + WS_XC), (const bf16*)(ws + WS_WG), M, 2 * LW, LB, LW}; pg8::GatesOrder S{F.G, cid};
+                pg8::EpiGates E{(const bf16*)(ws + WS_XC), (bf16*)(ws + WS_XB), (bf16*)(ws + WS_BB), ARG_IN(F, I_BGATES), ARG_IN(F, I_BGATES) + LW, (const float*)(ws + WS_C8), (float*)(ws + WS_SA), (float*)(ws + WS_SB)};
                 pg8::gemm_phase<pg8::EpiGates, pg8::GatesOrder, true>(F.lds + RING_OFF, g, S, E); p_weights_bubble(F, 2); } break;
-        case 5: if (EN(5)) p_scan1(F); break;
+        case 5: break;
         case 6: if (EN(6)) p_scan_carry(F); break;
         case 7: if (EN(6)) p_scan2(F); break;
         case 8: case 18: if (EN(7)) { const int layer = pid == 18; float* MOD = layer ? MOD1 : MOD0;
-                pg8::Gemm g; pg8::EpiResid E; pg8::StaticOrder S; S.init(M, D, F.G, cid);
-                if (layer == 0) { g = pg8::Gemm{(const bf16*)(ws + WS_Y), (const bf16*)(ws + WS_WOUT), M, D, LW, LW}; E = pg8::EpiResid{ARG_IN(F, I_X), ws + WS_XS, MOD + 2 * D, 6 * D, 0, 1}; }
-                else { g = pg8::Gemm{(const bf16*)((unsigned char*)F.out + DO_QB), (const bf16*)(ws + WS_WO), M, D, D, D}; E = pg8::EpiResid{ws + WS_XS, ws + WS_XS, MOD + 2 * D, 6 * D, 1, 1}; }
-                pg8::gemm_phase<pg8::EpiResid, pg8::StaticOrder, true>(F.lds + RING_OFF, g, S, E); } break;
+                pg8::StaticOrder S; S.init(M, D, F.G, cid);
+                pg8::Gemm g = layer == 0 ? pg8::Gemm{(const bf16*)(ws + WS_Y), (const bf16*)(ws + WS_WOUT), M, D, LW, LW} : pg8::Gemm{(const bf16*)((unsigned char*)F.out + DO_QB), (const bf16*)(ws + WS_WO), M, D, D, D};
+                if (fused) {
+                    pg8::RowSumSq st{(unsigned long long*)(ws + WS_XCHG) + (size_t)(layer ? 2 : 0) * 65536, (unsigned*)(ws + WS_CTL) + CW_SEAM + (layer ? 2 : 0) * 4096, (unsigned*)(ws + WS_CTL) + CW_TMO_X};
+                    pg8::EpiResidNorm E{layer ? (const void*)(ws + WS_XS) : (const void*)ARG_IN(F, I_X), layer, (bf16*)(ws + WS_XS), MOD + 2 * D, 6 * D, st, 0, nullptr,
+                                        1, (bf16*)(ws + (layer ? WS_H_F1 : WS_H_F0)), ARG_IN(F, I_NFFN) + layer * D, MOD + 3 * D, MOD + 4 * D, 6 * D, nullptr, nullptr, nullptr, nullptr, 0};
+                    pg8::gemm_phase<pg8::EpiResidNorm, pg8::StaticOrder, true>(F.lds + RING_OFF, g, S, E);
+                } else {
+                    pg8::EpiResid E = layer == 0 ? pg8::EpiResid{ARG_IN(F, I_X), ws + WS_XS, MOD + 2 * D, 6 * D, 0, 1} : pg8::EpiResid{ws + WS_XS, ws + WS_XS, MOD + 2 * D, 6 * D, 1, 1};
+                    pg8::gemm_phase<pg8::EpiResid, pg8::StaticOrder, true>(F.lds + RING_OFF, g, S, E); } } break;
         case 9: case 19: if (EN(8)) { const int layer = pid == 19; float* MOD = layer ? MOD1 : MOD0;
                 norm_mod_rows<1, true>(F, ws + WS_XS, ARG_IN(F, I_NFFN) + layer * D, MOD + 3 * D, MOD + 4 * D, 6 * D, (bf16*)(ws + (layer ? WS_H_F1 : WS_H_F0)), nullptr, nullptr, nullptr, 0, nullptr); } break;
         case 10: case 20: if (EN(9)) { const int layer = pid == 20;
-                pg8::Gemm g{(const bf16*)(ws + (layer ? WS_H_F1 : WS_H_F0)), (const bf16*)(ws + (layer ? WS_WGU1 : WS_WGU0)), M, 2 * FF, D, D}; pg8::StaticOrder S; S.init(M, 2 * FF, F.G, cid);
+                pg8::Gemm g{(const bf16*)(ws + (layer ? WS_H_F1 : WS_H_F0)), (const bf16*)(ws + (layer ? WS_WGU1 : WS_WGU0)), M, 2 * FF, D, D}; pg8::TailSplitOrder S; S.init(M, 2 * FF, F.G, cid);
                 pg8::EpiSwiGLU E{(bf16*)(ws + (layer ? WS_HF1 : WS_HF0))};
-                pg8::gemm_phase<pg8::EpiSwiGLU, pg8::StaticOrder, true>(F.lds + RING_OFF, g, S, E); } break;
+                pg8::gemm_phase<pg8::EpiSwiGLU, pg8::TailSplitOrder, true>(F.lds + RING_OFF, g, S, E); } break;
         case 11: case 21: if (EN(10)) { const int layer = pid == 21; float* MOD = layer ? MOD1 : MOD0;
                 pg8::Gemm g{(const bf16*)(ws + (layer ? WS_HF1 : WS_HF0)), (const bf16*)(ws + (layer ? WS_WD1 : WS_WD0)), M, D, FF, FF}; pg8::StaticOrder S; S.init(M, D, F.G, cid);
-                pg8::EpiResid E{ws + WS_XS, layer ? (void*)F.out : (void*)(ws + WS_XS), MOD + 5 * D, 6 * D, 1, layer ? 0 : 1};
-                pg8::gemm_phase<pg8::EpiResid, pg8::StaticOrder, true>(F.lds + RING_OFF, g, S, E); } break;
+                if (fused) {
+                    pg8::RowSumSq st{(unsigned long long*)(ws + WS_XCHG) + (size_t)(layer ? 3 : 1) * 65536, (unsigned*)(ws + WS_CTL) + CW_SEAM + (layer ? 3 : 1) * 4096, (unsigned*)(ws + WS_CTL) + CW_TMO_X};
+                    pg8::EpiResidNorm E = layer == 0
+                        ? pg8::EpiResidNorm{ws + WS_XS, 1, (bf16*)(ws + WS_XS), MOD + 5 * D, 6 * D, st, 0, nullptr, 2, (bf16*)(ws + WS_HKV), ARG_IN(F, I_KVNORM), KVMOD, KVMOD + D, 2 * D, (bf16*)(ws + WS_H_L1), ARG_IN(F, I_NMIX) + D, MOD1, MOD1 + D, 6 * D}
+                        : pg8::EpiResidNorm{ws + WS_XS, 1, (bf16*)(ws + WS_XS), MOD + 5 * D, 6 * D, st, 1, F.out, 0, nullptr, ARG_IN(F, I_FNORM), nullptr, nullptr, 0, nullptr, nullptr, nullptr, nullptr, 0};
+                    pg8::gemm_phase<pg8::EpiResidNorm, pg8::StaticOrder, true>(F.lds + RING_OFF, g, S, E);
+                } else {
+                    pg8::EpiResid E{ws + WS_XS, layer ? (void*)F.out : (void*)(ws + WS_XS), MOD + 5 * D, 6 * D, 1, layer ? 0 : 1};
+                    pg8::gemm_phase<pg8::EpiResid, pg8::StaticOrder, true>(F.lds + RING_OFF, g, S, E); } } break;
         case 12: if (EN(11)) norm_mod_rows<2, true>(F, ws + WS_XS, ARG_IN(F, I_KVNORM), KVMOD, KVMOD + D, 2 * D, (bf16*)(ws + WS_HKV), ARG_IN(F, I_NMIX) + D, MOD1, MOD1 + D, 6 * D, (bf16*)(ws + WS_H_L1)); break;
         case 13: if (EN(12)) {
                 for (int g3 = 0; g3 < 3; ++g3) {
                     pg8::Gemm g; pg8::EpiPlain E; pg8::StaticOrder S;
-                    if (g3 == 0) { g = pg8::Gemm{(const bf16*)(ws + WS_HKV), (const bf16*)(ws + WS_WKV), M, NKV * HD, D, D}; E = pg8::EpiPlain{(bf16*)((unsigned char*)F.out + DO_KB), NKV * HD, 1.0f}; S.init(M, NKV * HD, F.G, cid); }
-                    else if (g3 == 1) { g = pg8::Gemm{(const bf16*)(ws + WS_WKV) + (size_t)(NKV * HD) * D, (const bf16*)(ws + WS_HKV), NKV * HD, M, D, D}; E = pg8::EpiPlain{(bf16*)((unsigned char*)F.out + DO_VT), M, 1.0f};
+                    if (g3 == 0) { g = pg8::Gemm{(const bf16*)(ws + WS_HKV), (const bf16*)(ws + WS_WKV), M, NKV * HD, D, D}; E = pg8::EpiPlain{(bf16*)((unsigned char*)F.out + DO_KB), NKV * HD, 1.0f, (float*)(ws + WS_KMP)}; S.init(M, NKV * HD, F.G, cid); }
+                    else if (g3 == 1) { g = pg8::Gemm{(const bf16*)(ws + WS_WKV) + (size_t)(NKV * HD) * D, (const bf16*)(ws + WS_HKV), NKV * HD, M, D, D}; E = pg8::EpiPlain{(bf16*)((unsigned char*)F.out + DO_VT), M, 1.0f, nullptr};
                         S.init(NKV * HD, M, F.G, F.G >= 256 ? (cid + 128) % F.G : cid); }
-                    else { g = pg8::Gemm{(const bf16*)(ws + WS_H_L1), (const bf16*)(ws + WS_WQ), M, D, D, D}; E = pg8::EpiPlain{(bf16*)((unsigned char*)F.out + DO_QB), D, 0.08838834764831845f * LOG2E}; S.init(M, D, F.G, cid); }
+                    else { g = pg8::Gemm{(const bf16*)(ws + WS_H_L1), (const bf16*)(ws + WS_WQ), M, D, D, D}; E = pg8::EpiPlain{(bf16*)((unsigned char*)F.out + DO_QB), D, 0.08838834764831845f * LOG2E, nullptr}; S.init(M, D, F.G, cid); }
                     pg8::gemm_phase<pg8::EpiPlain, pg8::StaticOrder, true>(F.lds + RING_OFF, g, S, E);
                 } } break;
-        case 14: if (EN(13)) p_kmean(F); break;
+        case 14: break;
         case 15: if (EN(14)) p_gate(F); break;
         case 16: if (EN(15)) p_attn_sparse(F); break;
         case 17: if (EN(16)) p_attn_own(F); break;
         default: if (EN(22)) final_norm_rows(F, F.out, F.dry ? (float*)(ws + ACT) : F.out, ARG_IN(F, I_FNORM)); break;
         }
-        if (pid + 1 < hi || rep + 1 < nrep) { bar.bar = (unsigned*)(ws + WS_CTL) + CW_BAR; xcd_barrier(bar); }
+        if (pid + 1 < hi_eff || rep + 1 < nrep) { bar.bar = (unsigned*)(ws + WS_CTL) + CW_BAR; xcd_barrier(bar); }
       }
     }
 }
```

Result: faster. 1.057 ms (median of 2 runs) (-9.5%).
